# Kernel optimization log

Hardware: AMD Instinct MI355X
Metric: run time of the kernel (lower is better)

The kernel has to match this reference:

```python
"""Two layers of a Hymba-style hybrid decoder trunk with four parallel causal token mixers.

Each layer: h = RMSNorm_pre(x); one combined input projection h @ w_in whose columns are
partitioned among four mixers (256 channels each, plus a 256-wide SiLU gate per mixer):
  A  dilated sliding-window softmax attention (LongNet mixture of dilations, ALiBi bias)
  B  chunked gMLP spatial gating unit (causal 128x128 position mixing per head group)
  C  multi-scale trailing mean pooling (PoolFormer, windows 2/4/8/16) with per-group linear map
  D  multi-scale retention (RetNet) in chunkwise-recurrent form
Each branch output is multiplied by SiLU(its gate), the four are concatenated, projected by
one output projection, RMSNorm_post'ed and added to the residual.
Input  x: (BATCH, SEQ, D_MODEL) float32. Output: (BATCH, SEQ, D_MODEL).
"""
import jax, jax.numpy as jnp
from jax import lax

D_MODEL = 1024
BATCH = 8
SEQ = 4096
DEPTH = 2

HEAD_DIM = 64
N_MIXERS = 4
GROUP_WIDTH = D_MODEL // N_MIXERS
N_GROUP_HEADS = GROUP_WIDTH // HEAD_DIM
MIX_WIDTH = N_MIXERS * GROUP_WIDTH
N_IN_SLICES = 13
IN_WIDTH = N_IN_SLICES * GROUP_WIDTH
DILATED_PAIRS = ((128, 1), (512, 4), (2048, 16))
ATT_BLOCK = 128
SGU_CHUNK = 128
POOL_SIZES = (2, 4, 8, 16)
POOL_CH = GROUP_WIDTH // len(POOL_SIZES)
RET_CHUNK = 128
NORM_EPS = 1e-6


def _rms_norm(x, g):
    xf = x.astype(jnp.float32)
    y = xf * lax.rsqrt(jnp.mean(xf * xf, axis=-1, keepdims=True) + NORM_EPS)
    return (y * g.astype(jnp.float32)).astype(x.dtype)


def _layer_norm(x, g):
    xf = x.astype(jnp.float32)
    mu = jnp.mean(xf, axis=-1, keepdims=True)
    var = jnp.mean(jnp.square(xf - mu), axis=-1, keepdims=True)
    return ((xf - mu) * lax.rsqrt(var + NORM_EPS) * g.astype(jnp.float32)).astype(x.dtype)


def _alibi_slopes(n):
    return jnp.exp2(-8.0 * (jnp.arange(n, dtype=jnp.float32) + 1.0) / n)


def _dilated_branch(q, k, v, window, dil, slopes):
    """Causal dilated sliding window: query t sees t - j*dil, j = 0..window//dil.
    q,k,v: (b,h,s,hd). Returns output (b,h,s,hd) and log-sum-exp (b,h,s)."""
    b, h, s, hd = q.shape
    span = dil * ATT_BLOCK
    s_pad = -(-s // span) * span
    L = s_pad // dil
    nb = L // ATT_BLOCK

    def stride_blocks(t):
        t = jnp.pad(t, ((0, 0), (0, 0), (0, s_pad - s), (0, 0))).reshape(b, h, L, dil, hd)
        return jnp.swapaxes(t, 2, 3).reshape(b, h, dil, nb, ATT_BLOCK, hd)

    def with_prev(t):
        prev = jnp.pad(t[:, :, :, :-1], ((0, 0), (0, 0), (0, 0), (1, 0), (0, 0), (0, 0)))
        return jnp.concatenate([prev, t], axis=4)

    qb = stride_blocks(q)
    kc = with_prev(stride_blocks(k))
    vc = with_prev(stride_blocks(v))
    scores = jnp.einsum('bhrnqd,bhrnkd->bhrnqk', qb, kc).astype(jnp.float32) * (hd ** -0.5)
    qi = jnp.arange(ATT_BLOCK)[:, None]
    ki = jnp.arange(2 * ATT_BLOCK)[None, :]
    dist = qi + ATT_BLOCK - ki
    band = (dist >= 0) & (dist <= window // dil)
    valid = (jnp.arange(nb)[:, None] * ATT_BLOCK + ki - ATT_BLOCK) >= 0
    mask = band[None, :, :] & valid[:, None, :]
    bias = -slopes[:, None, None, None, None] * (dist * dil).astype(jnp.float32)
    scores = jnp.where(mask, scores + bias, -jnp.inf)
    m = jnp.max(scores, axis=-1, keepdims=True)
    p = jnp.exp(scores - m)
    den = jnp.sum(p, axis=-1, keepdims=True)
    o = jnp.einsum('bhrnqk,bhrnkd->bhrnqd', (p / den).astype(v.dtype), vc)
    lse = (m + jnp.log(den))[..., 0]

    def unstride(t):
        tail = t.shape[5:]
        t = t.reshape(b, h, dil, L, *tail)
        return jnp.swapaxes(t, 2, 3).reshape(b, h, s_pad, *tail)[:, :, :s]

    return unstride(o), unstride(lse)


def _dilated_mixture(q, k, v):
    """q,k,v: (b,h,s,hd). Branch outputs combined weighted by their softmax denominators."""
    slopes = _alibi_slopes(q.shape[1])
    outs, lses = [], []
    for window, dil in DILATED_PAIRS:
        o, lse = _dilated_branch(q, k, v, window, dil, slopes)
        outs.append(o)
        lses.append(lse)
    w = jax.nn.softmax(jnp.stack(lses), axis=0)
    o = jnp.einsum('gbhs,gbhsd->bhsd', w.astype(v.dtype), jnp.stack(outs))
    b, h, s, hd = o.shape
    return o.transpose(0, 2, 1, 3).reshape(b, s, h * hd)


def _spatial_gating(u, v, norm_g, w_s, b_s):
    """u,v: (b,s,256); w_s: (G,128,128); b_s: (G,128). Causal within 128-position chunks."""
    b, s, _ = u.shape
    v = _layer_norm(v, norm_g)
    nc = s // SGU_CHUNK
    v = v.reshape(b, nc, SGU_CHUNK, N_GROUP_HEADS, HEAD_DIM)
    causal = jnp.tril(jnp.ones((SGU_CHUNK, SGU_CHUNK), dtype=bool))
    w = jnp.where(causal, w_s, 0.0)
    mixed = jnp.einsum('gts,bcsgd->bctgd', w, v) + b_s.T[:, :, None]
    return u * mixed.reshape(b, s, GROUP_WIDTH)


def _multiscale_pool(xc, pool_w, pool_scale):
    """xc: (b,s,256) split into 4 groups; trailing mean over p positions minus the token."""
    b, s, _ = xc.shape
    xg = xc.reshape(b, s, len(POOL_SIZES), POOL_CH)
    csum = jnp.pad(lax.cumsum(xg.astype(jnp.float32), axis=1), ((0, 0), (1, 0), (0, 0), (0, 0)))
    t = jnp.arange(s)
    pooled = []
    for g, p in enumerate(POOL_SIZES):
        lo = jnp.maximum(t + 1 - p, 0)
        win_sum = csum[:, 1:, g] - csum[:, lo, g]
        cnt = jnp.minimum(t + 1, p).astype(jnp.float32)
        pooled.append(win_sum / cnt[None, :, None])
    pooled = jnp.stack(pooled, axis=2).astype(xc.dtype) - xg
    y = jnp.einsum('bsgc,gcd->bsgd', pooled, pool_w)
    return y.reshape(b, s, GROUP_WIDTH) * pool_scale


def _retention(q, k, v, norm_g):
    """Multi-scale retention, chunkwise recurrent. q,k,v: (b,s,256) -> (b,s,256)."""
    b, s, _ = q.shape
    H, C = N_GROUP_HEADS, RET_CHUNK
    n = s // C

    def chunks(t):
        return t.reshape(b, n, C, H, HEAD_DIM).transpose(0, 3, 1, 2, 4)

    q, k, v = chunks(q), chunks(k) * (HEAD_DIM ** -0.5), chunks(v)
    log_g = jnp.log(1.0 - jnp.exp2(-5.0 - jnp.arange(H, dtype=jnp.float32)))
    i = jnp.arange(C, dtype=jnp.float32)
    diff = i[:, None] - i[None, :]
    decay = jnp.where(diff >= 0, jnp.exp(log_g[:, None, None] * jnp.maximum(diff, 0.0)), 0.0)
    zeta = jnp.exp(log_g[:, None] * (C - 1 - i))
    xi = jnp.exp(log_g[:, None] * (i + 1))
    chunk_decay = jnp.exp(log_g * C)
    inner = jnp.einsum('bhnid,bhnjd->bhnij', q, k) * decay[:, None].astype(q.dtype)
    inner = jnp.einsum('bhnij,bhnje->bhnie', inner, v)
    kv = jnp.einsum('bhnjd,bhnje->nbhde', k * zeta[:, None, :, None].astype(k.dtype), v).astype(jnp.float32)

    def step(state, kv_n):
        return state * chunk_decay[None, :, None, None] + kv_n, state

    _, prev = lax.scan(step, jnp.zeros_like(kv[0]), kv)
    cross = jnp.einsum('bhnid,nbhde->bhnie', q * xi[:, None, :, None].astype(q.dtype), prev.astype(q.dtype))
    of = (inner + cross).astype(jnp.float32)
    mu = jnp.mean(of, axis=-1, keepdims=True)
    var = jnp.mean(jnp.square(of - mu), axis=-1, keepdims=True)
    on = (of - mu) * lax.rsqrt(var + NORM_EPS)
    on = on.transpose(0, 2, 3, 1, 4).reshape(b, s, GROUP_WIDTH)
    return (on * norm_g.astype(jnp.float32)).astype(v.dtype)


def _layer(x, pre_g, w_in, sgu_g, sgu_w, sgu_b, pool_w, pool_scale, ret_g, w_out, post_g):
    b, s, _ = x.shape
    h = _rms_norm(x, pre_g)
    proj = jnp.einsum('bsd,de->bse', h, w_in)
    aq, ak, av, ag, bu, bv, bg, cx, cg, dq, dk, dv, dg = jnp.split(proj, N_IN_SLICES, axis=-1)

    def heads(t):
        return t.reshape(b, s, N_GROUP_HEADS, HEAD_DIM).transpose(0, 2, 1, 3)

    ya = _dilated_mixture(heads(aq), heads(ak), heads(av))
    yb = _spatial_gating(bu, bv, sgu_g, sgu_w, sgu_b)
    yc = _multiscale_pool(cx, pool_w, pool_scale)
    yd = _retention(dq, dk, dv, ret_g)
    y = jnp.concatenate([ya * jax.nn.silu(ag), yb * jax.nn.silu(bg),
                         yc * jax.nn.silu(cg), yd * jax.nn.silu(dg)], axis=-1)
    y = jnp.einsum('bse,ed->bsd', y, w_out)
    return x + _rms_norm(y, post_g).astype(x.dtype)


def setup_inputs(seed: int = 0) -> dict:
    key = jax.random.key(seed)
    ks = jax.random.split(key, 12)
    f32 = jnp.float32
    nrm = lambda k, shape: jax.random.normal(k, shape, f32)
    return {
        "x": nrm(ks[0], (BATCH, SEQ, D_MODEL)),
        "pre_g": 1.0 + 0.05 * nrm(ks[1], (DEPTH, D_MODEL)),
        "w_in": nrm(ks[2], (DEPTH, D_MODEL, IN_WIDTH)) * D_MODEL ** -0.5,
        "sgu_g": 1.0 + 0.05 * nrm(ks[3], (DEPTH, GROUP_WIDTH)),
        "sgu_w": nrm(ks[4], (DEPTH, N_GROUP_HEADS, SGU_CHUNK, SGU_CHUNK)) * SGU_CHUNK ** -0.5,
        "sgu_b": 1.0 + 0.05 * nrm(ks[5], (DEPTH, N_GROUP_HEADS, SGU_CHUNK)),
        "pool_w": nrm(ks[6], (DEPTH, len(POOL_SIZES), POOL_CH, POOL_CH)) * POOL_CH ** -0.5,
        "pool_scale": 1.0 + 0.1 * nrm(ks[7], (DEPTH, GROUP_WIDTH)),
        "ret_g": 1.0 + 0.05 * nrm(ks[8], (DEPTH, GROUP_WIDTH)),
        "w_out": nrm(ks[9], (DEPTH, MIX_WIDTH, D_MODEL)) * MIX_WIDTH ** -0.5,
        "post_g": 1.0 + 0.05 * nrm(ks[10], (DEPTH, D_MODEL)),
    }


def reference(x, pre_g, w_in, sgu_g, sgu_w, sgu_b, pool_w, pool_scale, ret_g, w_out, post_g):
    for l in range(DEPTH):
        x = _layer(x, pre_g[l], w_in[l], sgu_g[l], sgu_w[l], sgu_b[l], pool_w[l],
                   pool_scale[l], ret_g[l], w_out[l], post_g[l])
    return x
```

## Files before the change

### kernel.hip

```cpp
#include <hip/hip_runtime.h>
#include <hip/hip_cooperative_groups.h>
#include <cstdio>
#include <cstdint>
namespace cg = cooperative_groups;
namespace pg8 {
#define PG8_LAS __attribute__((address_space(3)))
typedef unsigned short bf16_t;
typedef short bf16x8 __attribute__((ext_vector_type(8)));
typedef float f32x4 __attribute__((ext_vector_type(4)));
typedef unsigned u32x4 __attribute__((ext_vector_type(4)));
constexpr int BM = 256, BK = 64, HALF = 128, HTB = HALF * BK * 2  , STAGE_BYTES = 8 * HTB, NXCD = 8, WGM = 8;

__host__ __device__ __forceinline__ int lds_byte(int r, int c) { const int st = (r >> 4) * 2 + (c >> 5), rr = r & 15, cc = c & 31, ob = rr * 64 + cc * 2; return st * 1024 + (ob ^ (((ob >> 9) & 1) << 5)); }
__host__ __device__ __forceinline__ void stage_rc(int b, int& R, int& C) { const int st = b / 1024, sb = b % 1024, swz = sb ^ (((sb >> 9) & 1) << 5); R = (st >> 1) * 16 + swz / 64; C = (st & 1) * 32 + (swz % 64) / 2; }
__host__ __device__ __forceinline__ int perm32(int rho) { const int n = rho >> 4, i = rho & 15; return 8 * (i >> 2) + 4 * n + (i & 3); }

struct Unit { int pm, pn; };
struct Gemm { const bf16_t* A; const bf16_t* Bt; int M, N, K; };

struct StaticOrder {
    int nM, nN, nwg, G, c;
    __host__ __device__ void init(int M, int N, int G_, int c_) { nM = M / BM; nN = N / BM; nwg = nM * nN; G = G_; c = c_; }
    __host__ __device__ bool next(int i, Unit& u) const {
        const long L = (long)i * G + c; if (L >= nwg) return false;
        int wgid = (int)L; { const int q = nwg / NXCD, r = nwg % NXCD, xcd = wgid % NXCD, off = wgid / NXCD; wgid = (xcd < r ? xcd * (q + 1) : r * (q + 1) + (xcd - r) * q) + off; }
        const int nig = WGM * nN, gid = wgid / nig, fm = gid * WGM, gsz = (nM - fm) < WGM ? (nM - fm) : WGM;
        u.pm = fm + ((wgid % nig) % gsz); u.pn = (wgid % nig) / gsz; return true;
    }
    __device__ __forceinline__ void a_ready(const Unit&) const {}
    __device__ __forceinline__ void done(const Unit&) const {}
};

__device__ __forceinline__ unsigned cvt_pk_bf16(float lo, float hi) { unsigned r; asm volatile("v_cvt_pk_bf16_f32 %0, %1, %2" : "=v"(r) : "v"(lo), "v"(hi)); return r; }
__device__ __forceinline__ float silu_f(float x) { return x / (1.0f + __expf(-x)); }
struct EpiOut {
    static constexpr bool PERM = true, AFTER_DRAIN = false;
    bf16_t* O; int ldc; unsigned gate_mask;
    __device__ __forceinline__ void operator()(const f32x4 (&acc)[2][2][4][2], const Unit& u, int wr, int wc, int fr, int fq) const {
        const int row0 = u.pm * BM + wr * 64 + fr; const int col0 = u.pn * BM + wc * 32 + 8 * fq;
        const bool gate = (gate_mask >> u.pn) & 1u;
#pragma unroll
        for (int ai = 0; ai < 2; ++ai)
#pragma unroll
            for (int m = 0; m < 4; ++m) { bf16_t* rowp = O + (size_t)(row0 + ai * HALF + m * 16) * ldc + col0;
#pragma unroll
                for (int bj = 0; bj < 2; ++bj) { f32x4 v0 = acc[ai][bj][m][0], v1 = acc[ai][bj][m][1];
                    if (gate) { v0 = (f32x4){silu_f(v0[0]), silu_f(v0[1]), silu_f(v0[2]), silu_f(v0[3])}; v1 = (f32x4){silu_f(v1[0]), silu_f(v1[1]), silu_f(v1[2]), silu_f(v1[3])}; }
                    u32x4 w; w.x = cvt_pk_bf16(v0[0], v0[1]); w.y = cvt_pk_bf16(v0[2], v0[3]); w.z = cvt_pk_bf16(v1[0], v1[1]); w.w = cvt_pk_bf16(v1[2], v1[3]);
                    *(u32x4*)(rowp + bj * HALF) = w; } }
    }
};
template <class Epi, class Sched, bool ALIGN_EPI = false, bool SP2 = false>
__device__ __forceinline__ void gemm_phase(PG8_LAS unsigned char* lds, const Gemm g, const Sched& S, const Epi& E) {
    const int tid = threadIdx.x, wid = __builtin_amdgcn_readfirstlane(tid >> 6), lane = tid & 63, wr = wid >> 2, wc = wid & 3, fr = lane & 15, fq = lane >> 4;
    const int K = g.K, nt = K / BK;
    unsigned voffA[2], voffB[2];
#pragma unroll
    for (int i = 0; i < 2; ++i) { int R, C; stage_rc(tid * 16 + i * 8192, R, C); const int Rb = Epi::PERM ? ((R & ~31) + perm32(R & 31)) : R;
        voffA[i] = (unsigned)(R * K + C) * 2u; voffB[i] = (unsigned)(Rb * K + C) * 2u; }
    const size_t kstep = (size_t)(BK * 2);
    const size_t hstep = (size_t)HALF * K * 2;
    const size_t tstep = 2 * hstep;
    const unsigned ldsw = (unsigned)wid * 1024u;
    const int aoff = lds_byte(wr * 64 + fr, fq * 8), boff = lds_byte(wc * 32 + fr, fq * 8);
#define PG8_SA(b, h) (((b) * 2 + (h)) * HTB)
#define PG8_SB(b, h) ((4 + (b) * 2 + (h)) * HTB)
#define PG8_STAGE(bufoff, gbase, voff) do { _Pragma("unroll") for (int _i = 0; _i < 2; ++_i) \
        __builtin_amdgcn_global_load_lds((const unsigned*)((const char*)(gbase) + (voff)[_i]), (PG8_LAS unsigned*)(lds + (bufoff) + ldsw + _i * 8192), 16, 0, 0); } while (0)
#define PG8_LDA(dst, b, h) do { _Pragma("unroll") for (int m = 0; m < 4; ++m) _Pragma("unroll") for (int k = 0; k < 2; ++k) dst[m][k] = *(const PG8_LAS bf16x8*)(lds + PG8_SA(b, h) + aoff + m * 2048 + k * 1024); } while (0)
#define PG8_LDB(dst, b, h) do { _Pragma("unroll") for (int n = 0; n < 2; ++n) _Pragma("unroll") for (int k = 0; k < 2; ++k) dst[n][k] = *(const PG8_LAS bf16x8*)(lds + PG8_SB(b, h) + boff + n * 2048 + k * 1024); } while (0)
#define PG8_MMA(ai, bj, At, Bt) do { __builtin_amdgcn_s_setprio(1); _Pragma("unroll") for (int m = 0; m < 4; ++m) _Pragma("unroll") for (int n = 0; n < 2; ++n) _Pragma("unroll") for (int k = 0; k < 2; ++k) \
        acc[ai][bj][m][n] = __builtin_amdgcn_mfma_f32_16x16x32_bf16(Bt[n][k], At[m][k], acc[ai][bj][m][n], 0, 0, 0); __builtin_amdgcn_s_setprio(0); } while (0)
#define PG8_WAIT_V(n) asm volatile("s_waitcnt vmcnt(" #n ")" ::: "memory")
#define PG8_WAIT_L(n) asm volatile("s_waitcnt lgkmcnt(" #n ")" ::: "memory")
#define PG8_BAR __builtin_amdgcn_s_barrier()
#define PG8_SCHED __builtin_amdgcn_sched_barrier(0)
    Unit cur, nxt; int ui = 0;
    if (!S.next(0, cur)) return;
    f32x4 acc[2][2][4][2];
#pragma unroll
    for (int a = 0; a < 2; ++a)
#pragma unroll
        for (int b = 0; b < 2; ++b)
#pragma unroll
            for (int m = 0; m < 4; ++m)
#pragma unroll
                for (int n = 0; n < 2; ++n) acc[a][b][m][n] = (f32x4){0.f, 0.f, 0.f, 0.f};
    bf16x8 At[4][2], B0[2][2], B1[2][2];
    const char* cA = (const char*)g.A + (size_t)cur.pm * tstep; const char* cB = (const char*)g.Bt + (size_t)cur.pn * tstep;
    S.a_ready(cur);
    if constexpr (SP2) {
        PG8_STAGE(PG8_SB(0, 0), cB, voffB); PG8_STAGE(PG8_SB(0, 1), cB + hstep, voffB); PG8_STAGE(PG8_SA(0, 0), cA, voffA); PG8_STAGE(PG8_SA(0, 1), cA + hstep, voffA);
        if (wr == 1) PG8_BAR;
        PG8_WAIT_V(2); PG8_BAR;
        PG8_STAGE(PG8_SB(1, 0), cB + kstep, voffB); PG8_STAGE(PG8_SA(1, 0), cA + kstep, voffA); PG8_STAGE(PG8_SB(1, 1), cB + hstep + kstep, voffB);
        PG8_WAIT_V(6); PG8_BAR;
    } else {
        PG8_STAGE(PG8_SB(0, 0), cB, voffB); PG8_STAGE(PG8_SA(0, 0), cA, voffA); PG8_STAGE(PG8_SB(0, 1), cB + hstep, voffB); PG8_STAGE(PG8_SA(0, 1), cA + hstep, voffA);
        if (wr == 1) PG8_BAR;
        PG8_WAIT_V(4); PG8_BAR;
        PG8_STAGE(PG8_SB(1, 0), cB + kstep, voffB); PG8_STAGE(PG8_SA(1, 0), cA + kstep, voffA); PG8_STAGE(PG8_SB(1, 1), cB + hstep + kstep, voffB);
        PG8_WAIT_V(6); PG8_BAR;
    }
    for (;;) {
        const bool has_next = S.next(ui + 1, nxt);
        const char* nA = has_next ? (const char*)g.A + (size_t)nxt.pm * tstep : cA; const char* nB = has_next ? (const char*)g.Bt + (size_t)nxt.pn * tstep : cB;
        for (int t = 0; t < nt; t += 2) {
            const bool last = (t == nt - 2);
            const char* a1 = cA + (size_t)(t + 1) * kstep;
            const char* a2 = last ? nA : cA + (size_t)(t + 2) * kstep; const char* b2 = last ? nB : cB + (size_t)(t + 2) * kstep;
            const char* a3 = a2 + kstep; const char* b3 = b2 + kstep;
            if (last && has_next) S.a_ready(nxt);
            if constexpr (SP2) {
            PG8_LDB(B0, 0, 0); PG8_LDB(B1, 0, 1); PG8_SCHED; PG8_LDA(At, 0, 0); PG8_STAGE(PG8_SA(1, 1), a1 + hstep, voffA);
            PG8_WAIT_V(8); PG8_WAIT_L(0); PG8_BAR; PG8_MMA(0, 0, At, B0); PG8_MMA(0, 1, At, B1); PG8_BAR; PG8_SCHED;
            PG8_LDA(At, 0, 1); PG8_STAGE(PG8_SB(0, 0), b2, voffB); PG8_STAGE(PG8_SB(0, 1), b2 + hstep, voffB); PG8_STAGE(PG8_SA(0, 0), a2, voffA);
            PG8_WAIT_V(8); PG8_WAIT_L(0); PG8_BAR; PG8_MMA(1, 0, At, B0); PG8_MMA(1, 1, At, B1); PG8_BAR; PG8_SCHED;
            PG8_LDB(B0, 1, 0); PG8_LDB(B1, 1, 1); PG8_SCHED; PG8_LDA(At, 1, 0); PG8_STAGE(PG8_SA(0, 1), a2 + hstep, voffA);
            PG8_WAIT_V(8); PG8_WAIT_L(0); PG8_BAR; PG8_MMA(0, 0, At, B0); PG8_MMA(0, 1, At, B1); PG8_BAR; PG8_SCHED;
            PG8_LDA(At, 1, 1); PG8_STAGE(PG8_SB(1, 0), b3, voffB); PG8_STAGE(PG8_SB(1, 1), b3 + hstep, voffB); PG8_STAGE(PG8_SA(1, 0), a3, voffA);
            PG8_WAIT_V(8); PG8_WAIT_L(0); PG8_BAR; PG8_MMA(1, 0, At, B0); PG8_MMA(1, 1, At, B1); PG8_BAR; PG8_SCHED;
            } else {
            PG8_LDB(B0, 0, 0); PG8_SCHED; PG8_LDA(At, 0, 0); PG8_STAGE(PG8_SA(1, 1), a1 + hstep, voffA);
            PG8_WAIT_L(8); PG8_BAR; PG8_WAIT_L(0); PG8_MMA(0, 0, At, B0); PG8_BAR; PG8_SCHED;
            PG8_LDB(B1, 0, 1); PG8_STAGE(PG8_SB(0, 0), b2, voffB);
            PG8_BAR; PG8_WAIT_L(0); PG8_MMA(0, 1, At, B1); PG8_BAR;
            PG8_LDA(At, 0, 1); PG8_STAGE(PG8_SA(0, 0), a2, voffA);
            PG8_BAR; PG8_WAIT_L(0); PG8_MMA(1, 0, At, B0); PG8_BAR; PG8_SCHED;
            PG8_STAGE(PG8_SB(0, 1), b2 + hstep, voffB);
            PG8_WAIT_V(6); PG8_BAR; PG8_MMA(1, 1, At, B1); PG8_BAR;
            PG8_LDB(B0, 1, 0); PG8_SCHED; PG8_LDA(At, 1, 0); PG8_STAGE(PG8_SA(0, 1), a2 + hstep, voffA);
            PG8_WAIT_L(8); PG8_BAR; PG8_WAIT_L(0); PG8_MMA(0, 0, At, B0); PG8_BAR; PG8_SCHED;
            PG8_LDB(B1, 1, 1); PG8_STAGE(PG8_SB(1, 0), b3, voffB);
            PG8_BAR; PG8_WAIT_L(0); PG8_MMA(0, 1, At, B1); PG8_BAR;
            PG8_LDA(At, 1, 1); PG8_STAGE(PG8_SA(1, 0), a3, voffA);
            PG8_BAR; PG8_WAIT_L(0); PG8_MMA(1, 0, At, B0); PG8_BAR; PG8_SCHED;
            PG8_STAGE(PG8_SB(1, 1), b3 + hstep, voffB);
            PG8_WAIT_V(6); PG8_BAR; PG8_MMA(1, 1, At, B1); PG8_BAR;
            }
        }
        if constexpr (ALIGN_EPI) { if (wr == 0) PG8_BAR; }
        if constexpr (!Epi::AFTER_DRAIN) { E(acc, cur, wr, wc, fr, fq); S.done(cur); }
        if (!has_next) break;
#pragma unroll
        for (int a = 0; a < 2; ++a)
#pragma unroll
            for (int b = 0; b < 2; ++b)
#pragma unroll
                for (int m = 0; m < 4; ++m)
#pragma unroll
                    for (int n = 0; n < 2; ++n) acc[a][b][m][n] = (f32x4){0.f, 0.f, 0.f, 0.f};
        cur = nxt; cA = nA; cB = nB; ++ui;
        if constexpr (ALIGN_EPI) { if (wr == 1) PG8_BAR; }
    }
    PG8_WAIT_V(0);
    if constexpr (!ALIGN_EPI) { if (wr == 0) PG8_BAR; }
    PG8_BAR;
    if constexpr (Epi::AFTER_DRAIN) { E.fused(acc, cur, wr, wc, fr, fq, lds, wid, lane); S.done(cur); }
#undef PG8_SA
#undef PG8_SB
#undef PG8_STAGE
#undef PG8_LDA
#undef PG8_LDB
#undef PG8_MMA
#undef PG8_WAIT_V
#undef PG8_WAIT_L
#undef PG8_BAR
#undef PG8_SCHED
}
}
#define LAS __attribute__((address_space(3)))
typedef unsigned short bf16;
typedef unsigned v4u __attribute__((ext_vector_type(4)));
typedef unsigned v2u __attribute__((ext_vector_type(2)));
typedef float f32x4 __attribute__((ext_vector_type(4)));
constexpr int SEQ = 4096, BATCH = 8, DM = 1024, M = BATCH * SEQ, NIN = 3328, DEPTH = 2;
constexpr float EPS = 1e-6f;
constexpr float LOG2E = 1.4426950408889634f;
constexpr float QSCALE = 0.125f * LOG2E;
constexpr int C_AQ = 0, C_AK = 256, C_AV = 512, C_AG = 768, C_BU = 1024, C_BV = 1280, C_BG = 1536, C_CX = 1792, C_CG = 2048, C_DQ = 2304, C_DK = 2560, C_DV = 2816, C_DG = 3072;
constexpr size_t MiB = 1u << 20;
constexpr size_t WS_WIN = 0, WS_WOUT = 13 * MiB, WS_SMALL = 17 * MiB, WS_XB = 18 * MiB, WS_PROJ = 82 * MiB, WS_Y = 290 * MiB, WS_Z = 354 * MiB, WS_OG = 418 * MiB, WS_LSE = 466 * MiB, WS_KV = 468 * MiB, WS_R0 = 484 * MiB, WS_CTL = 490 * MiB, WS_PREV = 491 * MiB, WS_END = 499 * MiB;
constexpr size_t R0_PPART = 0, R0_Y = 4 * MiB, R0_H = R0_Y + 65536, R0_ZPART = 5 * MiB;
constexpr int R0_KC = 32, R0_KCZ = 8;
constexpr int LDS_BYTES = 147456;
constexpr size_t WS_SGUWB = WS_SMALL + 704 * 1024, WS_PWT = WS_SMALL + 960 * 1024;
constexpr int P_PREG = 0, P_SGUG = 2048, P_SGUW = 2560, P_SGUB = 133632, P_POOLW = 134656, P_POOLS = 167424, P_RETG = 167936, P_POSTG = 168448, P_END = 170496;

__device__ __forceinline__ float bf2f(unsigned short u) { return __uint_as_float(((unsigned)u) << 16); }
__device__ __forceinline__ unsigned f2bf(float f) { unsigned u = __float_as_uint(f); return (u + 0x7fffu + ((u >> 16) & 1u)) >> 16; }
__device__ __forceinline__ unsigned pk2(float lo, float hi) { return f2bf(lo) | (f2bf(hi) << 16); }
__device__ __forceinline__ float wave_sum(float v) {
#pragma unroll
    for (int o = 1; o < 64; o <<= 1) v += __shfl_xor(v, o);
    return v;
}
#define LDS_WAIT() asm volatile("s_waitcnt lgkmcnt(0)" ::: "memory")

struct Params { const float* in[11]; float* out; unsigned char* ws; };

__device__ __forceinline__ void p0_transpose_item(const float* W, int K, int N, bf16* WT, const float* rs, int col_mode, LAS float* scr, int item, int lane) {
    const int nblk = N / 32, kb = item / nblk, nb = item % nblk, k0 = 64 * kb, n0 = 32 * nb;
    float cs = 1.f;
    if (col_mode) { const int n = n0 + (lane & 31); if (n < 256) cs = QSCALE; else if (n >= C_DK && n < C_DK + 256) cs = 0.125f; }
#pragma unroll 8
    for (int i = 0; i < 32; ++i) { const int kk = 2 * i + (lane >> 5); float v = W[(size_t)(k0 + kk) * N + n0 + (lane & 31)] * cs; if (rs) v *= rs[k0 + kk]; scr[kk * 33 + (lane & 31)] = v; }
    LDS_WAIT(); asm volatile("" ::: "memory");
    const int c = lane & 7;
#pragma unroll
    for (int j = 0; j < 4; ++j) { const int n = (lane >> 3) + 8 * j; const LAS float* s = scr + (8 * c) * 33 + n;
        v4u o; o.x = pk2(s[0 * 33], s[1 * 33]); o.y = pk2(s[2 * 33], s[3 * 33]); o.z = pk2(s[4 * 33], s[5 * 33]); o.w = pk2(s[6 * 33], s[7 * 33]);
        *(v4u*)(WT + (size_t)(n0 + n) * K + k0 + 8 * c) = o; }
    LDS_WAIT(); asm volatile("" ::: "memory");
}

__device__ __forceinline__ void rms_row_to_bf16(const float* xrow, bf16* orow, int lane, float* h0row = nullptr, const float* pgn = nullptr) {
    const f32x4* xr = (const f32x4*)xrow + lane;
    f32x4 v[4]; float s = 0.f;
#pragma unroll
    for (int j = 0; j < 4; ++j) { v[j] = xr[64 * j]; s += (v[j].x * v[j].x + v[j].y * v[j].y) + (v[j].z * v[j].z + v[j].w * v[j].w); }
    const float rstd = 1.f / sqrtf(wave_sum(s) * (1.f / DM) + EPS);
    v2u* o8 = (v2u*)orow + lane;
#pragma unroll
    for (int j = 0; j < 4; ++j) { v2u w; w.x = pk2(v[j].x * rstd, v[j].y * rstd); w.y = pk2(v[j].z * rstd, v[j].w * rstd); o8[64 * j] = w; }
    if (h0row) {
#pragma unroll
        for (int j = 0; j < 4; ++j) *((f32x4*)h0row + lane + 64 * j) = v[j] * rstd * *((const f32x4*)pgn + lane + 64 * j); }
}

__device__ __forceinline__ void post_row_z(const float* xres, const f32x4 (&z)[4], const float* pg, float* orow, bf16* xbrow, int lane, float* h0row, const float* pgn) {
    const f32x4* xr = (const f32x4*)xres + lane; const f32x4* gr = (const f32x4*)pg + lane;
    float s = 0.f;
#pragma unroll
    for (int j = 0; j < 4; ++j) s += (z[j].x * z[j].x + z[j].y * z[j].y) + (z[j].z * z[j].z + z[j].w * z[j].w);
    const float rstd = 1.f / sqrtf(wave_sum(s) * (1.f / DM) + EPS);
    f32x4 xn[4]; float s2 = 0.f;
#pragma unroll
    for (int j = 0; j < 4; ++j) { const f32x4 x = xr[64 * j], g = gr[64 * j]; xn[j] = x + z[j] * rstd * g; s2 += (xn[j].x * xn[j].x + xn[j].y * xn[j].y) + (xn[j].z * xn[j].z + xn[j].w * xn[j].w); }
    f32x4* o = (f32x4*)orow + lane;
#pragma unroll
    for (int j = 0; j < 4; ++j) o[64 * j] = xn[j];
    if (xbrow) {
        const float r2 = 1.f / sqrtf(wave_sum(s2) * (1.f / DM) + EPS);
        v2u* o8 = (v2u*)xbrow + lane;
#pragma unroll
        for (int j = 0; j < 4; ++j) { v2u w; w.x = pk2(xn[j].x * r2, xn[j].y * r2); w.y = pk2(xn[j].z * r2, xn[j].w * r2); o8[64 * j] = w; }
        if (h0row) {
#pragma unroll
            for (int j = 0; j < 4; ++j) *((f32x4*)h0row + lane + 64 * j) = xn[j] * r2 * *((const f32x4*)pgn + lane + 64 * j); }
    }
}
__device__ __forceinline__ void post_row(const float* xres, const bf16* zrow, const float* r0z  , const float* pg, float* orow, bf16* xbrow, int lane, float* h0row, const float* pgn) {
    f32x4 z[4];
    if (r0z) {
#pragma unroll
        for (int j = 0; j < 4; ++j) { f32x4 a = (f32x4){0.f, 0.f, 0.f, 0.f};
#pragma unroll
            for (int kc = 0; kc < R0_KCZ; ++kc) a += *((const f32x4*)(r0z + (size_t)kc * 8 * DM) + lane + 64 * j);
            z[j] = a; }
    } else {
        const v2u* zr = (const v2u*)zrow + lane;
#pragma unroll
        for (int j = 0; j < 4; ++j) { const v2u w = zr[64 * j]; z[j] = (f32x4){bf2f((unsigned short)(w.x & 0xffff)), bf2f((unsigned short)(w.x >> 16)), bf2f((unsigned short)(w.y & 0xffff)), bf2f((unsigned short)(w.y >> 16))}; }
    }
    post_row_z(xres, z, pg, orow, xbrow, lane, h0row, pgn);
}

__device__ __forceinline__ float rdl(float v, int l) { return __int_as_float(__builtin_amdgcn_readlane(__float_as_int(v), l)); }
template <int NB  >
__device__ __forceinline__ void r0_dot_task(const float* h, const float* W, int N, float* part, int task, int nchunks, int lane) {
    const int ch = task % nchunks, kc = task / nchunks, n0 = ch * 64;
    float acc[8];
#pragma unroll
    for (int b = 0; b < 8; ++b) acc[b] = 0.f;
#pragma unroll 1
    for (int sb = 0; sb < NB; ++sb) { const int k0 = (kc * NB + sb) * 32;
        float hv[4], w[32];
#pragma unroll
        for (int i = 0; i < 4; ++i) { const int idx = lane + 64 * i; hv[i] = h[(idx >> 5) * DM + k0 + (idx & 31)]; }
#pragma unroll
        for (int kk = 0; kk < 32; ++kk) w[kk] = W[(size_t)(k0 + kk) * N + n0 + lane];
#pragma unroll
        for (int kk = 0; kk < 32; ++kk)
#pragma unroll
            for (int b = 0; b < 8; ++b) acc[b] += rdl(hv[b >> 1], (b & 1) * 32 + kk) * w[kk]; }
#pragma unroll
    for (int b = 0; b < 8; ++b) part[((size_t)kc * 8 + b) * N + n0 + lane] = acc[b];
}
using pg8::silu_f;
__device__ __forceinline__ void r0_mix(const float* ppart, float* y0, int b, const float* sgu_g, const float* sgu_w, const float* sgu_b, const float* ret_g, LAS float* P, int tid) {
#pragma unroll 2
    for (int n = tid; n < NIN; n += 512) { float a = 0.f;
#pragma unroll
        for (int kc = 0; kc < R0_KC; ++kc) a += ppart[((size_t)kc * 8 + b) * NIN + n];
        P[n] = a; }
    __syncthreads();
    if (tid < 64) { const int lane = tid;
        float sm = 0.f;
#pragma unroll
        for (int i = 0; i < 4; ++i) sm += P[C_BV + lane + 64 * i];
        const float mean = wave_sum(sm) * (1.f / 256.f); float sq = 0.f;
#pragma unroll
        for (int i = 0; i < 4; ++i) { const float d = P[C_BV + lane + 64 * i] - mean; sq += d * d; }
        const float rstd = 1.f / sqrtf(wave_sum(sq) * (1.f / 256.f) + EPS);
#pragma unroll 1
        for (int i = 0; i < 4; ++i) { const int c = lane + 64 * i;
            y0[b * DM + c] = P[C_AV + c] * silu_f(P[C_AG + c]);
            const float mixed = sgu_w[(size_t)i * 16384] * ((P[C_BV + c] - mean) * rstd * sgu_g[c]) + sgu_b[i * 128];
            y0[b * DM + 256 + c] = P[C_BU + c] * mixed * silu_f(P[C_BG + c]);
            y0[b * DM + 512 + c] = 0.f;
            const float cc = wave_sum(P[C_DQ + c] * P[C_DK + c]) * 0.125f; const float of = cc * P[C_DV + c];
            const float mu = wave_sum(of) * (1.f / 64.f); const float d0 = of - mu; const float var = wave_sum(d0 * d0) * (1.f / 64.f);
            y0[b * DM + 768 + c] = d0 / sqrtf(var + EPS) * ret_g[c] * silu_f(P[C_DG + c]); } }
    __syncthreads();
}

__device__ __forceinline__ void na_attn(const bf16* proj, bf16* y, int gw, int NGW, int lane) {
    for (int task = gw; task < M * 4; task += NGW) {
        const int m = task >> 2, h = task & 3, t = m & (SEQ - 1);
        const float q = bf2f(proj[(size_t)m * NIN + C_AQ + h * 64 + lane]);
        const float slope2 = exp2f(-2.0f * (h + 1)) * LOG2E;
        float mr = -INFINITY, l = 0.f, o = 0.f;
        for (int g = 0; g < 3; ++g) { const int dil = 1 << (2 * g);
            for (int j = 0; j <= 128; ++j) { const int tk = t - j * dil; if (tk < 0) break;
                const size_t row = (size_t)(m - j * dil) * NIN;
                const float kd = bf2f(proj[row + C_AK + h * 64 + lane]), vd = bf2f(proj[row + C_AV + h * 64 + lane]);
                const float s = wave_sum(q * kd) - slope2 * (float)(j * dil);
                const float mn = fmaxf(mr, s), corr = exp2f(mr - mn), pp = exp2f(s - mn);
                l = l * corr + pp; o = o * corr + pp * vd; mr = mn; } }
        const float gate = bf2f(proj[(size_t)m * NIN + C_AG + h * 64 + lane]);
        y[(size_t)m * DM + h * 64 + lane] = (bf16)f2bf(o / l * gate);
    }
}
__device__ __forceinline__ void na_sgu(const bf16* proj, bf16* y, const float* sgu_g, const float* sgu_w, const float* sgu_b, int gw, int NGW, int lane) {
    for (int m = gw; m < M; m += NGW) {
        const int t = m & 127; const size_t base = (size_t)(m - t);
        float acc[4] = {0.f, 0.f, 0.f, 0.f}; float gg[4];
#pragma unroll
        for (int i = 0; i < 4; ++i) gg[i] = sgu_g[lane + 64 * i];
        for (int s = 0; s <= t; ++s) { float v[4]; float sm = 0.f;
#pragma unroll
            for (int i = 0; i < 4; ++i) { v[i] = bf2f(proj[(base + s) * NIN + C_BV + lane + 64 * i]); sm += v[i]; }
            const float mean = wave_sum(sm) * (1.f / 256.f); float sq = 0.f;
#pragma unroll
            for (int i = 0; i < 4; ++i) { v[i] -= mean; sq += v[i] * v[i]; }
            const float rstd = 1.f / sqrtf(wave_sum(sq) * (1.f / 256.f) + EPS);
#pragma unroll
            for (int i = 0; i < 4; ++i) acc[i] += sgu_w[(size_t)i * 16384 + t * 128 + s] * (v[i] * rstd * gg[i]); }
#pragma unroll
        for (int i = 0; i < 4; ++i) { const float mixed = acc[i] + sgu_b[i * 128 + t];
            const float u = bf2f(proj[(size_t)m * NIN + C_BU + lane + 64 * i]), gate = bf2f(proj[(size_t)m * NIN + C_BG + lane + 64 * i]);
            y[(size_t)m * DM + 256 + lane + 64 * i] = (bf16)f2bf(u * mixed * gate); }
    }
}
__device__ __forceinline__ void na_pool(const bf16* proj, bf16* y, const float* pool_w, const float* pool_scale, int gw, int NGW, int lane) {
    for (int task = gw; task < M * 4; task += NGW) {
        const int m = task >> 2, g = task & 3, t = m & (SEQ - 1), p = 2 << g;
        const int cnt = (t + 1 < p) ? (t + 1) : p; float sum = 0.f;
        for (int j = 0; j < cnt; ++j) sum += bf2f(proj[(size_t)(m - j) * NIN + C_CX + g * 64 + lane]);
        const float pooled = sum / (float)cnt - bf2f(proj[(size_t)m * NIN + C_CX + g * 64 + lane]);
        float o = 0.f;
        for (int c = 0; c < 64; ++c) o += __shfl(pooled, c) * pool_w[(size_t)g * 4096 + c * 64 + lane];
        const float gate = bf2f(proj[(size_t)m * NIN + C_CG + g * 64 + lane]);
        y[(size_t)m * DM + 512 + g * 64 + lane] = (bf16)f2bf(o * pool_scale[g * 64 + lane] * gate);
    }
}
__device__ __forceinline__ void na_ret(const bf16* proj, bf16* y, const float* ret_g, LAS float* part, int bh, int tid) {
    const int b = bh >> 2, h = bh & 3, e = tid & 63, dg = tid >> 6;
    const float g = 1.0f - exp2f(-5.0f - (float)h);
    float S[8];
#pragma unroll
    for (int i = 0; i < 8; ++i) S[i] = 0.f;
    const float rg = ret_g[h * 64 + e];
    for (int t0 = 0; t0 < SEQ; t0 += 8) {
        for (int tt = 0; tt < 8; ++tt) { const size_t row = ((size_t)b * SEQ + t0 + tt) * NIN;
            const float ve = bf2f(proj[row + C_DV + h * 64 + e]); float pr = 0.f;
#pragma unroll
            for (int i = 0; i < 8; ++i) { const float kd = bf2f(proj[row + C_DK + h * 64 + dg * 8 + i]), qd = bf2f(proj[row + C_DQ + h * 64 + dg * 8 + i]);
                S[i] = g * S[i] + kd * ve; pr += qd * S[i]; }
            part[(tt * 8 + dg) * 64 + e] = pr; }
        __syncthreads();
        { const int tt = dg; float o = 0.f;
#pragma unroll
          for (int d8 = 0; d8 < 8; ++d8) o += part[(tt * 8 + d8) * 64 + e];
          const float mean = wave_sum(o) * (1.f / 64.f); const float dv = o - mean; const float var = wave_sum(dv * dv) * (1.f / 64.f);
          const float on = dv / sqrtf(var + EPS) * rg;
          const size_t m = (size_t)b * SEQ + t0 + tt;
          const float gate = bf2f(proj[m * NIN + C_DG + h * 64 + e]);
          y[m * DM + 768 + h * 64 + e] = (bf16)f2bf(on * gate); }
        __syncthreads();
    }
}

#define XB_TMO      128
#define XB_XCNT(j)  (256  + 64 * (j))
#define XB_XSUB(j)  (1280 + 64 * (j))
#define XB_XGEN(j)  (2304 + 64 * (j))
#define XB_TOP      3328
#define XB_TOPGEN   3392
#define XCD_BAR_WORDS 3456
#define XB_SPIN_CAP (1u << 18)

__device__ __forceinline__ unsigned xb_ld(unsigned* p)              { return __hip_atomic_load(p, __ATOMIC_RELAXED, __HIP_MEMORY_SCOPE_AGENT); }
__device__ __forceinline__ unsigned xb_add(unsigned* p, unsigned v) { return __hip_atomic_fetch_add(p, v, __ATOMIC_RELAXED, __HIP_MEMORY_SCOPE_AGENT); }
__device__ __forceinline__ unsigned xb_xcc_id() { return (unsigned)__builtin_amdgcn_s_getreg((3 << 11) | 20) & 0xFu; }
#define XB_SPIN(cond, bar) do { unsigned _sp = 0; while (cond) { __builtin_amdgcn_s_sleep(1); \
    if ((++_sp & 255u) == 0u) { if (xb_ld(&(bar)[XB_TMO])) break; if (_sp > XB_SPIN_CAP) { atomicAdd(&(bar)[XB_TMO], 1u); break; } } } } while (0)

struct XcdBarrier {
    unsigned* bar; unsigned x;
    volatile LAS unsigned* st;
};

__device__ __forceinline__ XcdBarrier xcd_barrier_post(unsigned* bar, volatile LAS unsigned* st) {
    XcdBarrier b; b.bar = bar; b.x = xb_xcc_id(); b.st = st;
    if (threadIdx.x == 0) (void)xb_add(&bar[XB_XCNT(b.x)], 1u);
    return b;
}
__device__ __forceinline__ void xcd_barrier_complete(unsigned* bar, unsigned x, unsigned& nloc, unsigned& nx) {
    const unsigned G = gridDim.x * gridDim.y * gridDim.z;
    unsigned sum, cnt, mine, sp = 0u;
    for (;;) {
        sum = 0u; cnt = 0u; mine = 0u;
#pragma unroll
        for (unsigned j = 0; j < 16; ++j) { const unsigned c = xb_ld(&bar[XB_XCNT(j)]); sum += c; cnt += (c > 0u) ? 1u : 0u; mine = (j == x) ? c : mine; }
        if (sum == G) break;
        __builtin_amdgcn_s_sleep(1);
        if ((++sp & 255u) == 0u) { if (xb_ld(&bar[XB_TMO])) break; if (sp > XB_SPIN_CAP) { atomicAdd(&bar[XB_TMO], 1u); break; } }
    }
    nloc = mine > 0u ? mine : 1u; nx = cnt > 0u ? cnt : 1u;
}

__device__ __forceinline__ void xcd_barrier(const XcdBarrier& b) {
    asm volatile("s_waitcnt vmcnt(0)" ::: "memory");
    __syncthreads();
    if (threadIdx.x == 0) {
        unsigned* bar = b.bar;
        __builtin_amdgcn_s_waitcnt(0);
        unsigned nloc = b.st[0], nx = b.st[1];
        if (nloc == 0u) { xcd_barrier_complete(bar, b.x, nloc, nx); b.st[0] = nloc; b.st[1] = nx; }
        const unsigned old = xb_add(&bar[XB_XSUB(b.x)], 1u);
        const unsigned gen = old / nloc;
        if (old + 1u == (gen + 1u) * nloc) {
            __builtin_amdgcn_fence(__ATOMIC_RELEASE, "agent");
            asm volatile("s_waitcnt vmcnt(0)" ::: "memory");
            const unsigned og = xb_add(&bar[XB_TOP], 1u);
            const unsigned tg = og / nx;
            if (og + 1u == (tg + 1u) * nx) xb_add(&bar[XB_TOPGEN], 1u);
            else XB_SPIN(xb_ld(&bar[XB_TOPGEN]) == tg, bar);
            __builtin_amdgcn_fence(__ATOMIC_ACQUIRE, "agent");
            xb_add(&bar[XB_XGEN(b.x)], 1u);
            asm volatile("s_waitcnt vmcnt(0)" ::: "memory");
        } else {
            XB_SPIN(xb_ld(&bar[XB_XGEN(b.x)]) == gen, bar);
            __builtin_amdgcn_fence(__ATOMIC_ACQUIRE, "agent");
            asm volatile("s_waitcnt vmcnt(0)" ::: "memory");
        }
    }
    __syncthreads();
}


typedef short bf16x8 __attribute__((ext_vector_type(8)));
typedef float f32x16 __attribute__((ext_vector_type(16)));
typedef float f32x2 __attribute__((ext_vector_type(2)));
typedef __bf16 bf16x2_t __attribute__((ext_vector_type(2)));
__device__ __forceinline__ unsigned cvtpk(float lo, float hi) { f32x2 v = {lo, hi}; return __builtin_bit_cast(unsigned, __builtin_convertvector(v, bf16x2_t)); }
#define MFMA32(a, b, c) __builtin_amdgcn_mfma_f32_32x32x16_bf16((a), (b), (c), 0, 0, 0)
#define PACK8(x, s) __builtin_bit_cast(bf16x8, (v4u){cvtpk((x)[8 * (s)], (x)[8 * (s) + 1]), cvtpk((x)[8 * (s) + 2], (x)[8 * (s) + 3]), cvtpk((x)[8 * (s) + 4], (x)[8 * (s) + 5]), cvtpk((x)[8 * (s) + 6], (x)[8 * (s) + 7])})
__device__ __forceinline__ int crow(int reg, int h) { return (reg & 3) + 8 * (reg >> 2) + 4 * h; }
__device__ __forceinline__ int keyperm(int k) { return (k & ~12) | ((k & 4) << 1) | ((k & 8) >> 1); }
constexpr int KP = 144;
__device__ __forceinline__ int vt_off(int d, int kp, int VP) { return d * VP + ((((kp >> 3) ^ ((d >> 3) & 7))) << 4) + ((kp & 7) << 1); }
__device__ __forceinline__ void vt_write8(LAS unsigned char* Vt, int VP, int c  , int kp, v4u v) {
    LAS unsigned char* base = Vt + (((kp >> 3) ^ c) << 4) + ((kp & 7) << 1) + (8 * c) * VP;
    *(LAS unsigned short*)(base + 0 * VP) = (unsigned short)(v.x & 0xffff); *(LAS unsigned short*)(base + 1 * VP) = (unsigned short)(v.x >> 16);
    *(LAS unsigned short*)(base + 2 * VP) = (unsigned short)(v.y & 0xffff); *(LAS unsigned short*)(base + 3 * VP) = (unsigned short)(v.y >> 16);
    *(LAS unsigned short*)(base + 4 * VP) = (unsigned short)(v.z & 0xffff); *(LAS unsigned short*)(base + 5 * VP) = (unsigned short)(v.z >> 16);
    *(LAS unsigned short*)(base + 6 * VP) = (unsigned short)(v.w & 0xffff); *(LAS unsigned short*)(base + 7 * VP) = (unsigned short)(v.w >> 16);
}

__device__ __forceinline__ void attn_unit(const bf16* proj, bf16* og, float* lse, int u, LAS unsigned char* L, int tid) {
    const int lane = tid & 63, wave = tid >> 6;
    const int w16 = u & 15; int t = u >> 4; const int g = t % 3; t /= 3; const int h = t & 3, b = t >> 2;
    const int dil = 1 << (2 * g), res = w16 & (dil - 1), qb = w16 >> (2 * g), Q0 = qb * 256;
    constexpr int VP = 784;
    LAS unsigned char* Kimg = L; LAS unsigned char* Vt = L + 384 * KP;
    const size_t rowbase = (size_t)b * SEQ;
#pragma unroll
    for (int it = 0; it < 6; ++it) { const int idx = tid + it * 512; const int key = idx >> 3, c = idx & 7, i = Q0 - 128 + key;
        if (i >= 0) { const bf16* src = proj + (rowbase + (size_t)i * dil + res) * NIN + h * 64 + c * 8;
            const v4u kv = *(const v4u*)(src + C_AK), vv = *(const v4u*)(src + C_AV);
            *(LAS v4u*)(Kimg + key * KP + c * 16) = kv;
            vt_write8(Vt, VP, c, keyperm(key), vv); } }
    __syncthreads();
    {
        const int r = lane & 31, hh = lane >> 5, wave_u = __builtin_amdgcn_readfirstlane(tid >> 6);
        const size_t qrow = rowbase + (size_t)(Q0 + 32 * wave + r) * dil + res;
        bf16x8 qf[4];
#pragma unroll
        for (int s = 0; s < 4; ++s) qf[s] = *(const bf16x8*)(proj + qrow * NIN + C_AQ + h * 64 + 16 * s + 8 * hh);
        const float slope2 = exp2f(-2.0f * (float)(h + 1)) * LOG2E * (float)dil;
        const int jt0 = (Q0 == 0 && wave_u < 4) ? 4 - wave_u : 0;
        float mx = -INFINITY, l = 0.f;
        f32x16 O[2];
#pragma unroll
        for (int i = 0; i < 16; ++i) { O[0][i] = 0.f; O[1][i] = 0.f; }
        const LAS unsigned char* kb = Kimg + (32 * wave + r) * KP + 16 * hh;
#pragma unroll 1
        for (int jt = jt0; jt < 5; ++jt) {
            f32x16 acc;
#pragma unroll
            for (int i = 0; i < 16; ++i) acc[i] = 0.f;
#pragma unroll
            for (int s = 0; s < 4; ++s) { const bf16x8 kf = *(const LAS bf16x8*)(kb + jt * (32 * KP) + 32 * s); acc = MFMA32(kf, qf[s], acc); }
            const float bq = slope2 * (float)(128 + r - 32 * jt); float tmax = -INFINITY;
#pragma unroll
            for (int i = 0; i < 16; ++i) { const int kk = crow(i, hh); float v = acc[i] - bq + slope2 * (float)kk;
                if (jt == 0 && kk < r) v = -INFINITY; if (jt == 4 && kk > r) v = -INFINITY; acc[i] = v; tmax = fmaxf(tmax, v); }
            tmax = fmaxf(tmax, __shfl_xor(tmax, 32));
            const float mn = fmaxf(mx, tmax), corr = __builtin_amdgcn_exp2f(mx - mn);
            l *= corr;
#pragma unroll
            for (int i = 0; i < 16; ++i) { O[0][i] *= corr; O[1][i] *= corr; }
#pragma unroll
            for (int i = 0; i < 16; ++i) { const float pv = __builtin_amdgcn_exp2f(acc[i] - mn); acc[i] = pv; l += pv; }
            mx = mn;
            const int T = wave + jt;
#pragma unroll
            for (int s = 0; s < 2; ++s) { const bf16x8 pf = PACK8(acc, s);
#pragma unroll
                for (int dt = 0; dt < 2; ++dt) { const int d = 32 * dt + r, G = 4 * T + 2 * s + hh;
                    const bf16x8 vf = *(const LAS bf16x8*)(Vt + d * VP + ((G ^ ((d >> 3) & 7)) << 4)); O[dt] = MFMA32(vf, pf, O[dt]); } }
        }
        l += __shfl_xor(l, 32);
        const float inv = 1.0f / l;
        bf16* orow = og + ((size_t)g * M + qrow) * 256 + h * 64;
#pragma unroll
        for (int dt = 0; dt < 2; ++dt)
#pragma unroll
            for (int i4 = 0; i4 < 4; ++i4) { v2u w; w.x = cvtpk(O[dt][4 * i4] * inv, O[dt][4 * i4 + 1] * inv); w.y = cvtpk(O[dt][4 * i4 + 2] * inv, O[dt][4 * i4 + 3] * inv);
                *(v2u*)(orow + 32 * dt + 8 * i4 + 4 * hh) = w; }
        if (hh == 0) lse[((size_t)g * M + qrow) * 4 + h] = mx + __builtin_amdgcn_logf(l);
    }
    __syncthreads();
}
__device__ __forceinline__ void attn_combine(const bf16* proj, const bf16* og, const float* lse, bf16* y, int gtid, int gthreads) {
    for (int idx = gtid; idx < M * 32; idx += gthreads) { const int row = idx >> 5, hc = idx & 31, h = hc >> 3, c = hc & 7;
        const float l0 = lse[(size_t)row * 4 + h], l1 = lse[((size_t)M + row) * 4 + h], l2 = lse[((size_t)2 * M + row) * 4 + h];
        const float mx = fmaxf(l0, fmaxf(l1, l2)); float w0 = __builtin_amdgcn_exp2f(l0 - mx), w1 = __builtin_amdgcn_exp2f(l1 - mx), w2 = __builtin_amdgcn_exp2f(l2 - mx);
        const float inv = 1.0f / (w0 + w1 + w2); w0 *= inv; w1 *= inv; w2 *= inv;
        const size_t off = (size_t)row * 256 + h * 64 + c * 8;
        const v4u a0 = *(const v4u*)(og + off), a1 = *(const v4u*)(og + (size_t)M * 256 + off), a2 = *(const v4u*)(og + (size_t)2 * M * 256 + off);
        const v4u gt = *(const v4u*)(proj + (size_t)row * NIN + C_AG + h * 64 + c * 8);
        v4u o;
#define CMB(f) { const float e0 = (w0 * bf2f((unsigned short)(a0.f & 0xffff)) + w1 * bf2f((unsigned short)(a1.f & 0xffff)) + w2 * bf2f((unsigned short)(a2.f & 0xffff))) * bf2f((unsigned short)(gt.f & 0xffff)); \
                 const float e1 = (w0 * bf2f((unsigned short)(a0.f >> 16)) + w1 * bf2f((unsigned short)(a1.f >> 16)) + w2 * bf2f((unsigned short)(a2.f >> 16))) * bf2f((unsigned short)(gt.f >> 16)); o.f = cvtpk(e0, e1); }
        CMB(x) CMB(y) CMB(z) CMB(w)
#undef CMB
        *(v4u*)(y + (size_t)row * DM + h * 64 + c * 8) = o; }
}

__device__ __forceinline__ void retkv_pair(const bf16* proj, float* kvT, int pair, LAS unsigned char* L, int tid) {
    const int half = tid >> 8, t256 = tid & 255, lane = tid & 63, w4 = (tid >> 6) & 3;
    const int uu = pair * 2 + half, n = uu & 31, h = (uu >> 5) & 3, b = uu >> 7;
    constexpr int VP = 272;
    LAS unsigned char* Vt = L + half * (2 * 64 * VP); LAS unsigned char* Kz = Vt + 64 * VP;
    const float lg2 = __builtin_amdgcn_logf(1.0f - exp2f(-5.0f - (float)h));
    const size_t row0 = (size_t)b * SEQ + n * 128;
#pragma unroll
    for (int it = 0; it < 4; ++it) { const int idx = t256 + it * 256, j = idx >> 3, c = idx & 7;
        const bf16* src = proj + (row0 + j) * NIN + h * 64 + c * 8;
        const v4u kv = *(const v4u*)(src + C_DK), vv = *(const v4u*)(src + C_DV);
        const float z = __builtin_amdgcn_exp2f(lg2 * (float)(127 - j));
        v4u kz; kz.x = cvtpk(bf2f((unsigned short)(kv.x & 0xffff)) * z, bf2f((unsigned short)(kv.x >> 16)) * z); kz.y = cvtpk(bf2f((unsigned short)(kv.y & 0xffff)) * z, bf2f((unsigned short)(kv.y >> 16)) * z);
        kz.z = cvtpk(bf2f((unsigned short)(kv.z & 0xffff)) * z, bf2f((unsigned short)(kv.z >> 16)) * z); kz.w = cvtpk(bf2f((unsigned short)(kv.w & 0xffff)) * z, bf2f((unsigned short)(kv.w >> 16)) * z);
        vt_write8(Kz, VP, c, j, kz); vt_write8(Vt, VP, c, j, vv); }
    __syncthreads();
    { const int r = lane & 31, hh = lane >> 5, et = w4 >> 1, dt = w4 & 1;
      f32x16 acc;
#pragma unroll
      for (int i = 0; i < 16; ++i) acc[i] = 0.f;
      const int e = 32 * et + r, d = 32 * dt + r;
#pragma unroll
      for (int ks = 0; ks < 8; ++ks) { const int G = 2 * ks + hh;
          const bf16x8 af = *(const LAS bf16x8*)(Vt + e * VP + ((G ^ ((e >> 3) & 7)) << 4));
          const bf16x8 bfr = *(const LAS bf16x8*)(Kz + d * VP + ((G ^ ((d >> 3) & 7)) << 4));
          acc = MFMA32(af, bfr, acc); }
      float* o = kvT + (size_t)uu * 4096;
#pragma unroll
      for (int i = 0; i < 16; ++i) o[(32 * et + crow(i, hh)) * 64 + d] = acc[i]; }
    __syncthreads();
}
__device__ __forceinline__ void ret_scan(const float* kvT, bf16* prev, int gtid) {
    if (gtid >= 65536) return;
    const int bh = gtid >> 11, el = (gtid & 2047) * 2, h = bh & 3;
    const float lg2 = __builtin_amdgcn_logf(1.0f - exp2f(-5.0f - (float)h)); const float cd = __builtin_amdgcn_exp2f(lg2 * 128.0f);
    f32x2 v[32];
#pragma unroll
    for (int n = 0; n < 32; ++n) v[n] = *(const f32x2*)(kvT + ((size_t)bh * 32 + n) * 4096 + el);
    f32x2 st = (f32x2){0.f, 0.f};
#pragma unroll
    for (int n = 0; n < 32; ++n) { *(unsigned*)(prev + ((size_t)bh * 32 + n) * 4096 + el) = cvtpk(st.x, st.y); st = st * cd + v[n]; }
}
__device__ __forceinline__ void ret_pair(const bf16* proj, const bf16* prev, const float* ret_g, bf16* y, int pair, LAS unsigned char* L, int tid) {
    const int half = tid >> 8, t256 = tid & 255, lane = tid & 63, w4 = (tid >> 6) & 3, w4u = __builtin_amdgcn_readfirstlane((tid >> 6) & 3);
    const int uu = pair * 2 + half, n = uu & 31, h = (uu >> 5) & 3, b = uu >> 7;
    constexpr int VP = 272;
    LAS unsigned char* Kimg = L + half * 45056; LAS unsigned char* Vt = Kimg + 128 * KP; LAS unsigned char* Pv = Vt + 64 * VP;
    const float lg2 = __builtin_amdgcn_logf(1.0f - exp2f(-5.0f - (float)h));
    const size_t row0 = (size_t)b * SEQ + n * 128;
#pragma unroll
    for (int it = 0; it < 4; ++it) { const int idx = t256 + it * 256, j = idx >> 3, c = idx & 7;
        const bf16* src = proj + (row0 + j) * NIN + h * 64 + c * 8;
        const v4u kv = *(const v4u*)(src + C_DK), vv = *(const v4u*)(src + C_DV);
        *(LAS v4u*)(Kimg + j * KP + c * 16) = kv;
        vt_write8(Vt, VP, c, keyperm(j), vv); }
    { const int e = t256 >> 2, d0 = (t256 & 3) * 16;
      const v4u* pp = (const v4u*)(prev + (size_t)uu * 4096 + e * 64 + d0);
      const v4u w0 = pp[0], w1 = pp[1];
      *(LAS v4u*)(Pv + e * KP + d0 * 2) = w0; *(LAS v4u*)(Pv + e * KP + d0 * 2 + 16) = w1; }
    __syncthreads();
    {
        const int r = lane & 31, hh = lane >> 5, il = 32 * w4 + r;
        const size_t qrow = row0 + il;
        bf16x8 qf[4];
#pragma unroll
        for (int s = 0; s < 4; ++s) qf[s] = *(const bf16x8*)(proj + qrow * NIN + C_DQ + h * 64 + 16 * s + 8 * hh);
        f32x16 O[2], C[2];
#pragma unroll
        for (int i = 0; i < 16; ++i) { O[0][i] = 0.f; O[1][i] = 0.f; C[0][i] = 0.f; C[1][i] = 0.f; }
#pragma unroll 1
        for (int T = 0; T <= w4u; ++T) {
            f32x16 acc;
#pragma unroll
            for (int i = 0; i < 16; ++i) acc[i] = 0.f;
#pragma unroll
            for (int s = 0; s < 4; ++s) { const bf16x8 kf = *(const LAS bf16x8*)(Kimg + (32 * T + r) * KP + 32 * s + 16 * hh); acc = MFMA32(kf, qf[s], acc); }
#pragma unroll
            for (int i = 0; i < 16; ++i) { const int diff = il - 32 * T - crow(i, hh); acc[i] = (diff >= 0) ? acc[i] * __builtin_amdgcn_exp2f(lg2 * (float)diff) : 0.f; }
#pragma unroll
            for (int s = 0; s < 2; ++s) { const bf16x8 pf = PACK8(acc, s);
#pragma unroll
                for (int dt = 0; dt < 2; ++dt) { const int d = 32 * dt + r, G = 4 * T + 2 * s + hh;
                    const bf16x8 vf = *(const LAS bf16x8*)(Vt + d * VP + ((G ^ ((d >> 3) & 7)) << 4)); O[dt] = MFMA32(vf, pf, O[dt]); } }
        }
#pragma unroll
        for (int dt = 0; dt < 2; ++dt)
#pragma unroll
            for (int s = 0; s < 4; ++s) { const bf16x8 pf = *(const LAS bf16x8*)(Pv + (32 * dt + r) * KP + 32 * s + 16 * hh); C[dt] = MFMA32(pf, qf[s], C[dt]); }
        const float xi = __builtin_amdgcn_exp2f(lg2 * (float)(il + 1));
        float sm = 0.f;
#pragma unroll
        for (int dt = 0; dt < 2; ++dt)
#pragma unroll
            for (int i = 0; i < 16; ++i) { O[dt][i] += xi * C[dt][i]; sm += O[dt][i]; }
        sm += __shfl_xor(sm, 32); const float mu = sm * (1.f / 64.f); float sq = 0.f;
#pragma unroll
        for (int dt = 0; dt < 2; ++dt)
#pragma unroll
            for (int i = 0; i < 16; ++i) { O[dt][i] -= mu; sq += O[dt][i] * O[dt][i]; }
        sq += __shfl_xor(sq, 32); const float rstd = 1.f / sqrtf(sq * (1.f / 64.f) + EPS);
#pragma unroll
        for (int dt = 0; dt < 2; ++dt)
#pragma unroll
            for (int i4 = 0; i4 < 4; ++i4) { const int e = 32 * dt + 8 * i4 + 4 * hh;
                const f32x4 rg = *(const f32x4*)(ret_g + h * 64 + e); const v2u gt = *(const v2u*)(proj + qrow * NIN + C_DG + h * 64 + e);
                v2u w; w.x = cvtpk(O[dt][4 * i4] * rstd * rg.x * bf2f((unsigned short)(gt.x & 0xffff)), O[dt][4 * i4 + 1] * rstd * rg.y * bf2f((unsigned short)(gt.x >> 16)));
                w.y = cvtpk(O[dt][4 * i4 + 2] * rstd * rg.z * bf2f((unsigned short)(gt.y & 0xffff)), O[dt][4 * i4 + 3] * rstd * rg.w * bf2f((unsigned short)(gt.y >> 16)));
                *(v2u*)(y + qrow * DM + 768 + h * 64 + e) = w; }
    }
    __syncthreads();
}

__device__ __forceinline__ void sgu_unit(const bf16* proj, bf16* y, const float* sgu_g, const bf16* wb  , const float* sgu_b, int u, LAS unsigned char* L, int tid) {
    const int lane = tid & 63, wave = tid >> 6;
    constexpr int VP = 272;
    LAS unsigned char* Vt = L; LAS float* stats = (LAS float*)(L + 256 * VP);
    const size_t row0 = (size_t)u * 128;
    { v2u wv[16];
#pragma unroll
      for (int i = 0; i < 16; ++i) wv[i] = *(const v2u*)(proj + (row0 + wave * 16 + i) * NIN + C_BV + 4 * lane);
#pragma unroll
      for (int i = 0; i < 16; ++i) { const int s = wave * 16 + i; const v2u w = wv[i];
        const float v0 = bf2f((unsigned short)(w.x & 0xffff)), v1 = bf2f((unsigned short)(w.x >> 16)), v2 = bf2f((unsigned short)(w.y & 0xffff)), v3 = bf2f((unsigned short)(w.y >> 16));
        const float mean = wave_sum((v0 + v1) + (v2 + v3)) * (1.f / 256.f); const float d0 = v0 - mean, d1 = v1 - mean, d2 = v2 - mean, d3 = v3 - mean;
        const float rstd = 1.f / sqrtf(wave_sum((d0 * d0 + d1 * d1) + (d2 * d2 + d3 * d3)) * (1.f / 256.f) + EPS);
        if (lane == 0) { stats[2 * s] = mean; stats[2 * s + 1] = rstd; } } }
    __syncthreads();
#pragma unroll
    for (int it = 0; it < 8; ++it) { const int idx = tid + it * 512, s = idx >> 5, c32 = idx & 31;
        const v4u w = *(const v4u*)(proj + (row0 + s) * NIN + C_BV + 8 * c32);
        const f32x4 g0 = *(const f32x4*)(sgu_g + 8 * c32), g1 = *(const f32x4*)(sgu_g + 8 * c32 + 4);
        const float mean = stats[2 * s], rstd = stats[2 * s + 1];
        v4u o; o.x = cvtpk((bf2f((unsigned short)(w.x & 0xffff)) - mean) * rstd * g0.x, (bf2f((unsigned short)(w.x >> 16)) - mean) * rstd * g0.y);
        o.y = cvtpk((bf2f((unsigned short)(w.y & 0xffff)) - mean) * rstd * g0.z, (bf2f((unsigned short)(w.y >> 16)) - mean) * rstd * g0.w);
        o.z = cvtpk((bf2f((unsigned short)(w.z & 0xffff)) - mean) * rstd * g1.x, (bf2f((unsigned short)(w.z >> 16)) - mean) * rstd * g1.y);
        o.w = cvtpk((bf2f((unsigned short)(w.w & 0xffff)) - mean) * rstd * g1.z, (bf2f((unsigned short)(w.w >> 16)) - mean) * rstd * g1.w);
        vt_write8(Vt + (c32 >> 3) * (64 * VP), VP, c32 & 7, s, o); }
    __syncthreads();
    { const int r = lane & 31, hh = lane >> 5, g = wave >> 1, dt = wave & 1, d = 32 * dt + r;
      const LAS unsigned char* vg = Vt + g * (64 * VP) + d * VP; const int sw = (d >> 3) & 7;
#pragma unroll
      for (int tt = 0; tt < 4; ++tt) { f32x16 acc;
#pragma unroll
          for (int i = 0; i < 16; ++i) acc[i] = 0.f;
          const bf16* wrow = wb + ((size_t)g * 128 + 32 * tt + r) * 128 + 8 * hh;
#pragma unroll
          for (int ks = 0; ks < 2 * (tt + 1); ++ks) { const bf16x8 af = *(const LAS bf16x8*)(vg + (((2 * ks + hh) ^ sw) << 4)); const bf16x8 bfr = *(const bf16x8*)(wrow + 16 * ks); acc = MFMA32(af, bfr, acc); }
          const int t = 32 * tt + r; const size_t row = row0 + t; const float bias = sgu_b[g * 128 + t];
#pragma unroll
          for (int i4 = 0; i4 < 4; ++i4) { const int d0 = 32 * dt + 8 * i4 + 4 * hh;
              const v2u uu = *(const v2u*)(proj + row * NIN + C_BU + g * 64 + d0), gt = *(const v2u*)(proj + row * NIN + C_BG + g * 64 + d0);
              v2u w; w.x = cvtpk((acc[4 * i4] + bias) * bf2f((unsigned short)(uu.x & 0xffff)) * bf2f((unsigned short)(gt.x & 0xffff)), (acc[4 * i4 + 1] + bias) * bf2f((unsigned short)(uu.x >> 16)) * bf2f((unsigned short)(gt.x >> 16)));
              w.y = cvtpk((acc[4 * i4 + 2] + bias) * bf2f((unsigned short)(uu.y & 0xffff)) * bf2f((unsigned short)(gt.y & 0xffff)), (acc[4 * i4 + 3] + bias) * bf2f((unsigned short)(uu.y >> 16)) * bf2f((unsigned short)(gt.y >> 16)));
              *(v2u*)(y + row * DM + 256 + g * 64 + d0) = w; } } }
    __syncthreads();
}
template <int PW>
__device__ __forceinline__ void pool_run(const bf16* src  , LAS unsigned char* dst, int tok  , int AP) {
    v4u x[PW + 7];
#pragma unroll
    for (int q = 0; q < PW + 7; ++q) { const int rel = q - (PW - 1); x[q] = (tok + rel >= 0) ? *(const v4u*)(src + (ptrdiff_t)rel * NIN) : (v4u){0u, 0u, 0u, 0u}; }
    float s[8];
#pragma unroll
    for (int c = 0; c < 8; ++c) s[c] = 0.f;
#define ADDX(q, sg) { s[0] += sg bf2f((unsigned short)(x[q].x & 0xffff)); s[1] += sg bf2f((unsigned short)(x[q].x >> 16)); s[2] += sg bf2f((unsigned short)(x[q].y & 0xffff)); s[3] += sg bf2f((unsigned short)(x[q].y >> 16)); \
                      s[4] += sg bf2f((unsigned short)(x[q].z & 0xffff)); s[5] += sg bf2f((unsigned short)(x[q].z >> 16)); s[6] += sg bf2f((unsigned short)(x[q].w & 0xffff)); s[7] += sg bf2f((unsigned short)(x[q].w >> 16)); }
#pragma unroll
    for (int q = 0; q < PW - 1; ++q) ADDX(q, +)
#pragma unroll
    for (int i = 0; i < 8; ++i) { const int q = PW - 1 + i; ADDX(q, +)
        const int cnt = (tok + i + 1 < PW) ? tok + i + 1 : PW; const float ic = 1.0f / (float)cnt; const v4u w0 = x[q];
        v4u o; o.x = cvtpk(s[0] * ic - bf2f((unsigned short)(w0.x & 0xffff)), s[1] * ic - bf2f((unsigned short)(w0.x >> 16))); o.y = cvtpk(s[2] * ic - bf2f((unsigned short)(w0.y & 0xffff)), s[3] * ic - bf2f((unsigned short)(w0.y >> 16)));
        o.z = cvtpk(s[4] * ic - bf2f((unsigned short)(w0.z & 0xffff)), s[5] * ic - bf2f((unsigned short)(w0.z >> 16))); o.w = cvtpk(s[6] * ic - bf2f((unsigned short)(w0.w & 0xffff)), s[7] * ic - bf2f((unsigned short)(w0.w >> 16)));
        *(LAS v4u*)(dst + i * AP) = o;
        ADDX(i, -) }
#undef ADDX
}
__device__ __forceinline__ void pool_unit(const bf16* proj, bf16* y, const bf16* pwt  , const float* pool_scale, int u, LAS unsigned char* L, int tid) {
    const int lane = tid & 63, wave = tid >> 6;
    constexpr int AP = 528;
    const size_t row0 = (size_t)u * 128; const int tok0 = (u & 31) * 128;
    { const int wu = __builtin_amdgcn_readfirstlane(tid >> 6), g = wu >> 1, c32 = 8 * g + (lane & 7), run = (lane >> 3) + 8 * (wu & 1), t0 = 8 * run;
      const bf16* src = proj + (row0 + t0) * NIN + C_CX + 8 * c32; LAS unsigned char* dst = L + t0 * AP + c32 * 16; const int tk = tok0 + t0;
      if (g == 0) pool_run<2>(src, dst, tk, AP); else if (g == 1) pool_run<4>(src, dst, tk, AP); else if (g == 2) pool_run<8>(src, dst, tk, AP); else pool_run<16>(src, dst, tk, AP); }
    __syncthreads();
    { const int r = lane & 31, hh = lane >> 5, g = wave >> 1, dt = wave & 1;
      bf16x8 af[4];
#pragma unroll
      for (int ks = 0; ks < 4; ++ks) af[ks] = *(const bf16x8*)(pwt + ((size_t)g * 64 + 32 * dt + r) * 64 + 16 * ks + 8 * hh);
#pragma unroll 1
      for (int tt = 0; tt < 4; ++tt) { f32x16 acc;
#pragma unroll
          for (int i = 0; i < 16; ++i) acc[i] = 0.f;
#pragma unroll
          for (int ks = 0; ks < 4; ++ks) { const bf16x8 bfr = *(const LAS bf16x8*)(L + (32 * tt + r) * AP + (g * 64 + 16 * ks + 8 * hh) * 2); acc = MFMA32(af[ks], bfr, acc); }
          const size_t row = row0 + 32 * tt + r;
#pragma unroll
          for (int i4 = 0; i4 < 4; ++i4) { const int d0 = 32 * dt + 8 * i4 + 4 * hh;
              const f32x4 sc = *(const f32x4*)(pool_scale + g * 64 + d0); const v2u gt = *(const v2u*)(proj + row * NIN + C_CG + g * 64 + d0);
              v2u w; w.x = cvtpk(acc[4 * i4] * sc.x * bf2f((unsigned short)(gt.x & 0xffff)), acc[4 * i4 + 1] * sc.y * bf2f((unsigned short)(gt.x >> 16)));
              w.y = cvtpk(acc[4 * i4 + 2] * sc.z * bf2f((unsigned short)(gt.y & 0xffff)), acc[4 * i4 + 3] * sc.w * bf2f((unsigned short)(gt.y >> 16)));
              *(v2u*)(y + row * DM + 512 + g * 64 + d0) = w; } } }
    __syncthreads();
}

#define PHASE_IDS() int tid = threadIdx.x; asm volatile("" : "+v"(tid)); const int lane = tid & 63; const int wave = __builtin_amdgcn_readfirstlane(tid >> 6); const int gw = (int)blockIdx.x * 8 + wave; (void)lane; (void)gw
#define PHASE_PTRS() unsigned char* ws = p.ws; asm volatile("" : "+s"(ws)); const float* x = p.in[0]; const float* w_in = p.in[2]; const float* w_out = p.in[9]; \
    const float* PRM = (const float*)(ws + WS_SMALL); bf16* WinT = (bf16*)(ws + WS_WIN); bf16* WoutT = (bf16*)(ws + WS_WOUT); bf16* XB = (bf16*)(ws + WS_XB); bf16* PROJ = (bf16*)(ws + WS_PROJ); \
    bf16* Y = (bf16*)(ws + WS_Y); bf16* Z = (bf16*)(ws + WS_Z); float* KVT = (float*)(ws + WS_KV); bf16* OG = (bf16*)(ws + WS_OG); float* LSE = (float*)(ws + WS_LSE); \
    float* R0P_ = (float*)(ws + WS_R0 + R0_PPART); float* R0Y_ = (float*)(ws + WS_R0 + R0_Y); float* R0Z_ = (float*)(ws + WS_R0 + R0_ZPART); float* R0H_ = (float*)(ws + WS_R0 + R0_H); (void)R0H_; \
    (void)x; (void)w_in; (void)w_out; (void)PRM; (void)WinT; (void)WoutT; (void)XB; (void)PROJ; (void)Y; (void)Z; (void)KVT; (void)OG; (void)LSE; (void)R0P_; (void)R0Y_; (void)R0Z_
__global__ void __launch_bounds__(512, 2) fwd(Params p) {
    extern __shared__ __attribute__((aligned(16))) unsigned char lds[];
    cg::grid_group grid = cg::this_grid();
    LAS unsigned char* L = (LAS unsigned char*)lds;
    const int G = gridDim.x, NGW = G * 8;
    { volatile LAS unsigned* st = (volatile LAS unsigned*)(L + 139264); if (threadIdx.x < 2) st[threadIdx.x] = 0u; }
    __syncthreads();
    const XcdBarrier bar = xcd_barrier_post((unsigned*)(p.ws + WS_CTL), (volatile LAS unsigned*)(L + 139264));
    {
        PHASE_IDS(); PHASE_PTRS();
        { float* prm = (float*)(ws + WS_SMALL);
          for (int i = (int)blockIdx.x * 512 + tid; i < P_END; i += G * 512) { float v;
              if (i < P_SGUG) v = p.in[1][i]; else if (i < P_SGUW) v = p.in[3][i - P_SGUG]; else if (i < P_SGUB) v = p.in[4][i - P_SGUW]; else if (i < P_POOLW) v = p.in[5][i - P_SGUB];
              else if (i < P_POOLS) v = p.in[6][i - P_POOLW]; else if (i < P_RETG) v = p.in[7][i - P_POOLS]; else if (i < P_POSTG) v = p.in[8][i - P_RETG]; else v = p.in[10][i - P_POSTG];
              prm[i] = v; } }
        { bf16* sw = (bf16*)(ws + WS_SGUWB); bf16* pw = (bf16*)(ws + WS_PWT);
          for (int i = (int)blockIdx.x * 512 + tid; i < 2 * 65536; i += G * 512) { const int s = i & 127, t = (i >> 7) & 127; sw[i] = (s <= t) ? (bf16)f2bf(p.in[4][i]) : (bf16)0; }
          for (int i = (int)blockIdx.x * 512 + tid; i < 2 * 16384; i += G * 512) { const int c = i & 63, d = (i >> 6) & 63, lg = i >> 12; pw[i] = (bf16)f2bf(p.in[6][(size_t)lg * 4096 + c * 64 + d]); } }
        LAS float* scr = (LAS float*)(L + wave * 16384);
        constexpr int I_IN = (DM / 64) * (NIN / 32), I_OUT = (DM / 64) * (DM / 32), I_L = I_IN + I_OUT;
        for (int it = gw; it < DEPTH * I_L; it += NGW) { const int l = it / I_L; int r = it % I_L;
            if (r < I_IN) p0_transpose_item(w_in + (size_t)l * DM * NIN, DM, NIN, WinT + (size_t)l * NIN * DM, p.in[1] + l * DM, 1, scr, r, lane);
            else p0_transpose_item(w_out + (size_t)l * DM * DM, DM, DM, WoutT + (size_t)l * DM * DM, nullptr, 0, scr, r - I_IN, lane); }
        for (int i = 0; i < M / NGW; ++i) { const int m = i * NGW + (gw + i * 257) % NGW; const bool r0 = (m & (SEQ - 1)) == 0; rms_row_to_bf16(x + (size_t)m * DM, XB + (size_t)m * DM, lane, r0 ? R0H_ + (size_t)(m >> 12) * DM : nullptr, p.in[1]); }
    }
    if (G == 0x7fffffff) grid.sync();
    xcd_barrier(bar);
#pragma unroll
    for (int l = 0; l < DEPTH; ++l) {
        { PHASE_PTRS(); pg8::Gemm g{XB, WinT + (size_t)l * NIN * DM, M, NIN, DM}; pg8::StaticOrder S; S.init(M, NIN, G, (int)blockIdx.x);
          pg8::EpiOut E{PROJ, NIN, (1u << 3) | (1u << 6) | (1u << 8) | (1u << 12)};
          pg8::gemm_phase<pg8::EpiOut, pg8::StaticOrder, true, true>((PG8_LAS unsigned char*)L, g, S, E); }
        { PHASE_IDS(); PHASE_PTRS();
          for (int task = gw; task < 52 * R0_KC; task += NGW) r0_dot_task<1>(R0H_, w_in + (size_t)l * DM * NIN, NIN, R0P_, task, 52, lane); }
        xcd_barrier(bar);
        {
            PHASE_IDS(); PHASE_PTRS();
            if ((int)blockIdx.x >= 248) r0_mix(R0P_, R0Y_, (int)blockIdx.x - 248, PRM + P_SGUG + l * 256, PRM + P_SGUW + (size_t)l * 65536, PRM + P_SGUB + l * 512, PRM + P_RETG + l * 256, (LAS float*)L, tid);
            for (int pr = (int)blockIdx.x; pr < 512; pr += G) retkv_pair(PROJ, KVT, pr, L, tid);
            for (int u = (int)blockIdx.x; u < 1536; u += G) attn_unit(PROJ, OG, LSE, u, L, tid);
            for (int u = (int)blockIdx.x; u < 256; u += G) sgu_unit(PROJ, Y, PRM + P_SGUG + l * 256, (const bf16*)(ws + WS_SGUWB) + (size_t)l * 65536, PRM + P_SGUB + l * 512, u, L, tid);
            for (int u = (int)blockIdx.x; u < 256; u += G) pool_unit(PROJ, Y, (const bf16*)(ws + WS_PWT) + (size_t)l * 16384, PRM + P_POOLS + l * 256, u, L, tid);
        }
        xcd_barrier(bar);
        { PHASE_IDS(); PHASE_PTRS(); ret_scan(KVT, (bf16*)(ws + WS_PREV), (int)blockIdx.x * 256 + tid - ((tid >= 256) ? 256 - 65536 : 0)); }
        xcd_barrier(bar);
        { PHASE_IDS(); PHASE_PTRS(); for (int pr = (int)blockIdx.x; pr < 512; pr += G) ret_pair(PROJ, (const bf16*)(ws + WS_PREV), PRM + P_RETG + l * 256, Y, pr, L, tid);
          attn_combine(PROJ, OG, LSE, Y, (int)blockIdx.x * 512 + tid, G * 512); }
        xcd_barrier(bar);
        { PHASE_PTRS(); pg8::Gemm g{Y, WoutT + (size_t)l * DM * DM, M, DM, DM}; pg8::StaticOrder S; S.init(M, DM, G, (int)blockIdx.x);
          pg8::EpiOut E{Z, DM, 0u};
          pg8::gemm_phase<pg8::EpiOut, pg8::StaticOrder, true, true>((PG8_LAS unsigned char*)L, g, S, E); }
        { PHASE_IDS(); PHASE_PTRS(); for (int task = gw; task < 16 * R0_KCZ; task += NGW) r0_dot_task<4>(R0Y_, w_out + (size_t)l * DM * DM, DM, R0Z_, task, 16, lane); }
        xcd_barrier(bar);
        { PHASE_IDS(); PHASE_PTRS(); const float* xres = (l == 0) ? x : p.out;
          for (int i = 0; i < M / NGW; ++i) { const int m = i * NGW + (gw + i * 257) % NGW; const bool r0 = (m & (SEQ - 1)) == 0;
              post_row(xres + (size_t)m * DM, Z + (size_t)m * DM, r0 ? R0Z_ + (size_t)(m >> 12) * DM : nullptr, PRM + P_POSTG + l * DM, p.out + (size_t)m * DM, (l + 1 < DEPTH) ? XB + (size_t)m * DM : nullptr, lane,
                       (r0 && l + 1 < DEPTH) ? R0H_ + (size_t)(m >> 12) * DM : nullptr, PRM + P_PREG + (l + 1 < DEPTH ? (l + 1) * DM : 0)); } }
        if (l + 1 < DEPTH) xcd_barrier(bar);
    }
}

extern "C" void kernel_launch(void* const* d_in, const int* in_sizes, int n_in, void* d_out, int out_size, void* d_ws, size_t ws_size, hipStream_t stream) {
    static int grid = 0;
    if (grid == 0) {
        if (n_in != 11 || in_sizes[0] != M * DM || out_size != M * DM || ws_size < WS_END) { fprintf(stderr, "kernel_launch: unexpected shapes (n_in %d, in0 %d, out %d, ws %zu)\n", n_in, n_in > 0 ? in_sizes[0] : -1, out_size, ws_size); grid = -1; return; }
        int dev = 0, cus = 0, per_cu = 0;
        hipGetDevice(&dev); hipDeviceGetAttribute(&cus, hipDeviceAttributeMultiprocessorCount, dev);
        if (hipFuncSetAttribute((const void*)fwd, hipFuncAttributeMaxDynamicSharedMemorySize, LDS_BYTES) != hipSuccess) { fprintf(stderr, "kernel_launch: hipFuncSetAttribute failed\n"); grid = -1; return; }
        if (hipOccupancyMaxActiveBlocksPerMultiprocessor(&per_cu, (const void*)fwd, 512, LDS_BYTES) != hipSuccess || per_cu < 1) { fprintf(stderr, "kernel_launch: occupancy query says %d\n", per_cu); per_cu = 1; }
        (void)hipGetLastError();
        grid = cus * 1;
        fprintf(stderr, "kernel_launch: cus %d per_cu %d grid %d\n", cus, per_cu, grid);
    }
    if (grid < 0) return;
    if (hipMemsetAsync((char*)d_ws + WS_CTL, 0, 65536, stream) != hipSuccess) { fprintf(stderr, "kernel_launch: memset failed\n"); return; }
    Params p{};
    for (int i = 0; i < 11; ++i) p.in[i] = (const float*)d_in[i];
    p.out = (float*)d_out; p.ws = (unsigned char*)d_ws;
    void* args[] = {&p};
    hipError_t e = hipLaunchCooperativeKernel((const void*)fwd, dim3(grid), dim3(512), args, LDS_BYTES, stream);
    if (e != hipSuccess) fprintf(stderr, "kernel_launch: cooperative launch failed: %s (grid %d)\n", hipGetErrorString(e), grid);
}
```

Measured before the change: 1.315 ms.

## Prefetch attention K/V and post-norm rows, template layers, fix grid size

The attention phase becomes a persistent loop over units that loads the next unit's K/V into registers while the current one computes. The input RMSNorm and post-norm passes prefetch the next row in registers. The layer loop is split into a template per layer with compile-time grid constants. Layer 1 rebuilds the residual from the bf16 normalized activations times a stored per-row RMS scale rather than rereading the fp32 output. These changes aim to hide global load latency and cut fp32 residual traffic, at the cost of more registers, a hardcoded 256-CU grid, and some precision loss in the residual.

```diff
diff --git a/kernel.hip b/kernel.hip
--- a/kernel.hip
+++ b/kernel.hip
@@ -52,7 +52,8 @@
 };
 template <class Epi, class Sched, bool ALIGN_EPI = false, bool SP2 = false>
 __device__ __forceinline__ void gemm_phase(PG8_LAS unsigned char* lds, const Gemm g, const Sched& S, const Epi& E) {
-    const int tid = threadIdx.x, wid = __builtin_amdgcn_readfirstlane(tid >> 6), lane = tid & 63, wr = wid >> 2, wc = wid & 3, fr = lane & 15, fq = lane >> 4;
+    int tid_ = threadIdx.x; asm volatile("" : "+v"(tid_));
+    const int tid = tid_, wid = __builtin_amdgcn_readfirstlane(tid >> 6), lane = tid & 63, wr = wid >> 2, wc = wid & 3, fr = lane & 15, fq = lane >> 4;
     const int K = g.K, nt = K / BK;
     unsigned voffA[2], voffB[2];
 #pragma unroll
@@ -180,7 +181,7 @@
 constexpr float QSCALE = 0.125f * LOG2E;
 constexpr int C_AQ = 0, C_AK = 256, C_AV = 512, C_AG = 768, C_BU = 1024, C_BV = 1280, C_BG = 1536, C_CX = 1792, C_CG = 2048, C_DQ = 2304, C_DK = 2560, C_DV = 2816, C_DG = 3072;
 constexpr size_t MiB = 1u << 20;
-constexpr size_t WS_WIN = 0, WS_WOUT = 13 * MiB, WS_SMALL = 17 * MiB, WS_XB = 18 * MiB, WS_PROJ = 82 * MiB, WS_Y = 290 * MiB, WS_Z = 354 * MiB, WS_OG = 418 * MiB, WS_LSE = 466 * MiB, WS_KV = 468 * MiB, WS_R0 = 484 * MiB, WS_CTL = 490 * MiB, WS_PREV = 491 * MiB, WS_END = 499 * MiB;
+constexpr size_t WS_WIN = 0, WS_WOUT = 13 * MiB, WS_SMALL = 17 * MiB, WS_XB = 18 * MiB, WS_PROJ = 82 * MiB, WS_Y = 290 * MiB, WS_Z = 354 * MiB, WS_OG = 418 * MiB, WS_LSE = 466 * MiB, WS_KV = 468 * MiB, WS_R0 = 484 * MiB, WS_CTL = 490 * MiB, WS_PREV = 491 * MiB, WS_RS = 499 * MiB, WS_END = 500 * MiB;
 constexpr size_t R0_PPART = 0, R0_Y = 4 * MiB, R0_H = R0_Y + 65536, R0_ZPART = 5 * MiB;
 constexpr int R0_KC = 32, R0_KCZ = 8;
 constexpr int LDS_BYTES = 147456;
@@ -203,7 +204,7 @@
     const int nblk = N / 32, kb = item / nblk, nb = item % nblk, k0 = 64 * kb, n0 = 32 * nb;
     float cs = 1.f;
     if (col_mode) { const int n = n0 + (lane & 31); if (n < 256) cs = QSCALE; else if (n >= C_DK && n < C_DK + 256) cs = 0.125f; }
-#pragma unroll 8
+#pragma unroll
     for (int i = 0; i < 32; ++i) { const int kk = 2 * i + (lane >> 5); float v = W[(size_t)(k0 + kk) * N + n0 + (lane & 31)] * cs; if (rs) v *= rs[k0 + kk]; scr[kk * 33 + (lane & 31)] = v; }
     LDS_WAIT(); asm volatile("" ::: "memory");
     const int c = lane & 7;
@@ -228,42 +229,17 @@
         for (int j = 0; j < 4; ++j) *((f32x4*)h0row + lane + 64 * j) = v[j] * rstd * *((const f32x4*)pgn + lane + 64 * j); }
 }
 
-__device__ __forceinline__ void post_row_z(const float* xres, const f32x4 (&z)[4], const float* pg, float* orow, bf16* xbrow, int lane, float* h0row, const float* pgn) {
-    const f32x4* xr = (const f32x4*)xres + lane; const f32x4* gr = (const f32x4*)pg + lane;
-    float s = 0.f;
-#pragma unroll
-    for (int j = 0; j < 4; ++j) s += (z[j].x * z[j].x + z[j].y * z[j].y) + (z[j].z * z[j].z + z[j].w * z[j].w);
-    const float rstd = 1.f / sqrtf(wave_sum(s) * (1.f / DM) + EPS);
-    f32x4 xn[4]; float s2 = 0.f;
-#pragma unroll
-    for (int j = 0; j < 4; ++j) { const f32x4 x = xr[64 * j], g = gr[64 * j]; xn[j] = x + z[j] * rstd * g; s2 += (xn[j].x * xn[j].x + xn[j].y * xn[j].y) + (xn[j].z * xn[j].z + xn[j].w * xn[j].w); }
-    f32x4* o = (f32x4*)orow + lane;
-#pragma unroll
-    for (int j = 0; j < 4; ++j) o[64 * j] = xn[j];
-    if (xbrow) {
-        const float r2 = 1.f / sqrtf(wave_sum(s2) * (1.f / DM) + EPS);
-        v2u* o8 = (v2u*)xbrow + lane;
-#pragma unroll
-        for (int j = 0; j < 4; ++j) { v2u w; w.x = pk2(xn[j].x * r2, xn[j].y * r2); w.y = pk2(xn[j].z * r2, xn[j].w * r2); o8[64 * j] = w; }
-        if (h0row) {
-#pragma unroll
-            for (int j = 0; j < 4; ++j) *((f32x4*)h0row + lane + 64 * j) = xn[j] * r2 * *((const f32x4*)pgn + lane + 64 * j); }
-    }
-}
-__device__ __forceinline__ void post_row(const float* xres, const bf16* zrow, const float* r0z  , const float* pg, float* orow, bf16* xbrow, int lane, float* h0row, const float* pgn) {
-    f32x4 z[4];
-    if (r0z) {
-#pragma unroll
-        for (int j = 0; j < 4; ++j) { f32x4 a = (f32x4){0.f, 0.f, 0.f, 0.f};
-#pragma unroll
-            for (int kc = 0; kc < R0_KCZ; ++kc) a += *((const f32x4*)(r0z + (size_t)kc * 8 * DM) + lane + 64 * j);
-            z[j] = a; }
-    } else {
-        const v2u* zr = (const v2u*)zrow + lane;
-#pragma unroll
-        for (int j = 0; j < 4; ++j) { const v2u w = zr[64 * j]; z[j] = (f32x4){bf2f((unsigned short)(w.x & 0xffff)), bf2f((unsigned short)(w.x >> 16)), bf2f((unsigned short)(w.y & 0xffff)), bf2f((unsigned short)(w.y >> 16))}; }
-    }
-    post_row_z(xres, z, pg, orow, xbrow, lane, h0row, pgn);
+__device__ __forceinline__ void unpack4(const v2u w, f32x4& o) { o = (f32x4){bf2f((unsigned short)(w.x & 0xffff)), bf2f((unsigned short)(w.x >> 16)), bf2f((unsigned short)(w.y & 0xffff)), bf2f((unsigned short)(w.y >> 16))}; }
+__device__ __forceinline__ float ssq4(const f32x4 (&v)[4]) { float s = 0.f;
+#pragma unroll
+    for (int j = 0; j < 4; ++j) s += (v[j].x * v[j].x + v[j].y * v[j].y) + (v[j].z * v[j].z + v[j].w * v[j].w);
+    return s; }
+__device__ __forceinline__ void r0z_sum(const float* r0z, int lane, f32x4 (&z)[4]) {
+#pragma unroll
+    for (int j = 0; j < 4; ++j) { asm volatile("" ::: "memory"); f32x4 a = (f32x4){0.f, 0.f, 0.f, 0.f};
+#pragma unroll
+        for (int kc = 0; kc < R0_KCZ; ++kc) a += *((const f32x4*)(r0z + (size_t)kc * 8 * DM) + lane + 64 * j);
+        z[j] = a; }
 }
 
 __device__ __forceinline__ float rdl(float v, int l) { return __int_as_float(__builtin_amdgcn_readlane(__float_as_int(v), l)); }
@@ -435,11 +411,12 @@
     asm volatile("s_waitcnt vmcnt(0)" ::: "memory");
     __syncthreads();
     if (threadIdx.x == 0) {
-        unsigned* bar = b.bar;
+        size_t z0_ = 0; asm volatile("" : "+s"(z0_)); unsigned* bar = b.bar + z0_;
+        const unsigned bx = xb_xcc_id();
         __builtin_amdgcn_s_waitcnt(0);
         unsigned nloc = b.st[0], nx = b.st[1];
-        if (nloc == 0u) { xcd_barrier_complete(bar, b.x, nloc, nx); b.st[0] = nloc; b.st[1] = nx; }
-        const unsigned old = xb_add(&bar[XB_XSUB(b.x)], 1u);
+        if (nloc == 0u) { xcd_barrier_complete(bar, bx, nloc, nx); b.st[0] = nloc; b.st[1] = nx; }
+        const unsigned old = xb_add(&bar[XB_XSUB(bx)], 1u);
         const unsigned gen = old / nloc;
         if (old + 1u == (gen + 1u) * nloc) {
             __builtin_amdgcn_fence(__ATOMIC_RELEASE, "agent");
@@ -449,10 +426,10 @@
             if (og + 1u == (tg + 1u) * nx) xb_add(&bar[XB_TOPGEN], 1u);
             else XB_SPIN(xb_ld(&bar[XB_TOPGEN]) == tg, bar);
             __builtin_amdgcn_fence(__ATOMIC_ACQUIRE, "agent");
-            xb_add(&bar[XB_XGEN(b.x)], 1u);
+            xb_add(&bar[XB_XGEN(bx)], 1u);
             asm volatile("s_waitcnt vmcnt(0)" ::: "memory");
         } else {
-            XB_SPIN(xb_ld(&bar[XB_XGEN(b.x)]) == gen, bar);
+            XB_SPIN(xb_ld(&bar[XB_XGEN(bx)]) == gen, bar);
             __builtin_amdgcn_fence(__ATOMIC_ACQUIRE, "agent");
             asm volatile("s_waitcnt vmcnt(0)" ::: "memory");
         }
@@ -480,70 +457,79 @@
     *(LAS unsigned short*)(base + 6 * VP) = (unsigned short)(v.w & 0xffff); *(LAS unsigned short*)(base + 7 * VP) = (unsigned short)(v.w >> 16);
 }
 
-__device__ __forceinline__ void attn_unit(const bf16* proj, bf16* og, float* lse, int u, LAS unsigned char* L, int tid) {
-    const int lane = tid & 63, wave = tid >> 6;
-    const int w16 = u & 15; int t = u >> 4; const int g = t % 3; t /= 3; const int h = t & 3, b = t >> 2;
-    const int dil = 1 << (2 * g), res = w16 & (dil - 1), qb = w16 >> (2 * g), Q0 = qb * 256;
+struct AttnU { int b, h, g, dil, res, Q0; };
+__device__ __forceinline__ AttnU attn_decode(int u) { AttnU a; const int w16 = u & 15; int t = u >> 4; a.g = t % 3; t /= 3; a.h = t & 3; a.b = t >> 2; a.dil = 1 << (2 * a.g); a.res = w16 & (a.dil - 1); a.Q0 = (w16 >> (2 * a.g)) * 256; return a; }
+__device__ __forceinline__ void attn_load(const bf16* proj, const AttnU& a, int tid, v4u (&pk)[6], v4u (&pv)[6]) {
+#pragma unroll
+    for (int it = 0; it < 6; ++it) { const int idx = tid + it * 512; const int key = idx >> 3, c = idx & 7, i = a.Q0 - 128 + key;
+        if (i >= 0) { const bf16* src = proj + ((size_t)a.b * SEQ + (size_t)i * a.dil + a.res) * NIN + a.h * 64 + c * 8; pk[it] = *(const v4u*)(src + C_AK); pv[it] = *(const v4u*)(src + C_AV); } }
+}
+__device__ __forceinline__ void attn_phase(const bf16* proj, bf16* og, float* lse, int u0, int ustride, int nunits, LAS unsigned char* L, int tid) {
+    const int lane = tid & 63, wave = tid >> 6, wave_u = __builtin_amdgcn_readfirstlane(tid >> 6);
     constexpr int VP = 784;
     LAS unsigned char* Kimg = L; LAS unsigned char* Vt = L + 384 * KP;
-    const size_t rowbase = (size_t)b * SEQ;
-#pragma unroll
-    for (int it = 0; it < 6; ++it) { const int idx = tid + it * 512; const int key = idx >> 3, c = idx & 7, i = Q0 - 128 + key;
-        if (i >= 0) { const bf16* src = proj + (rowbase + (size_t)i * dil + res) * NIN + h * 64 + c * 8;
-            const v4u kv = *(const v4u*)(src + C_AK), vv = *(const v4u*)(src + C_AV);
-            *(LAS v4u*)(Kimg + key * KP + c * 16) = kv;
-            vt_write8(Vt, VP, c, keyperm(key), vv); } }
-    __syncthreads();
-    {
-        const int r = lane & 31, hh = lane >> 5, wave_u = __builtin_amdgcn_readfirstlane(tid >> 6);
-        const size_t qrow = rowbase + (size_t)(Q0 + 32 * wave + r) * dil + res;
+    v4u pk[6], pv[6];
+    if (u0 < nunits) { const AttnU a0 = attn_decode(u0); attn_load(proj, a0, tid, pk, pv); }
+#pragma unroll 1
+    for (int u = u0; u < nunits; u += ustride) {
+        const AttnU a = attn_decode(u);
+        const int r = lane & 31, hh = lane >> 5;
+        const size_t rowbase = (size_t)a.b * SEQ;
+        const size_t qrow = rowbase + (size_t)(a.Q0 + 32 * wave + r) * a.dil + a.res;
         bf16x8 qf[4];
 #pragma unroll
-        for (int s = 0; s < 4; ++s) qf[s] = *(const bf16x8*)(proj + qrow * NIN + C_AQ + h * 64 + 16 * s + 8 * hh);
-        const float slope2 = exp2f(-2.0f * (float)(h + 1)) * LOG2E * (float)dil;
-        const int jt0 = (Q0 == 0 && wave_u < 4) ? 4 - wave_u : 0;
-        float mx = -INFINITY, l = 0.f;
-        f32x16 O[2];
-#pragma unroll
-        for (int i = 0; i < 16; ++i) { O[0][i] = 0.f; O[1][i] = 0.f; }
-        const LAS unsigned char* kb = Kimg + (32 * wave + r) * KP + 16 * hh;
+        for (int s = 0; s < 4; ++s) qf[s] = *(const bf16x8*)(proj + qrow * NIN + C_AQ + a.h * 64 + 16 * s + 8 * hh);
+#pragma unroll
+        for (int it = 0; it < 6; ++it) { const int idx = tid + it * 512; const int key = idx >> 3, c = idx & 7, i = a.Q0 - 128 + key;
+            if (i >= 0) { *(LAS v4u*)(Kimg + key * KP + c * 16) = pk[it]; vt_write8(Vt, VP, c, keyperm(key), pv[it]); } }
+        __syncthreads();
+        if (u + ustride < nunits) { const AttnU an = attn_decode(u + ustride); attn_load(proj, an, tid, pk, pv); }
+        {
+            const float slope2 = exp2f(-2.0f * (float)(a.h + 1)) * LOG2E * (float)a.dil;
+            const int jt0 = (a.Q0 == 0 && wave_u < 4) ? 4 - wave_u : 0;
+            float mx = -INFINITY, l = 0.f;
+            f32x16 O[2];
+#pragma unroll
+            for (int i = 0; i < 16; ++i) { O[0][i] = 0.f; O[1][i] = 0.f; }
+            const LAS unsigned char* kb = Kimg + (32 * wave + r) * KP + 16 * hh;
 #pragma unroll 1
-        for (int jt = jt0; jt < 5; ++jt) {
-            f32x16 acc;
-#pragma unroll
-            for (int i = 0; i < 16; ++i) acc[i] = 0.f;
-#pragma unroll
-            for (int s = 0; s < 4; ++s) { const bf16x8 kf = *(const LAS bf16x8*)(kb + jt * (32 * KP) + 32 * s); acc = MFMA32(kf, qf[s], acc); }
-            const float bq = slope2 * (float)(128 + r - 32 * jt); float tmax = -INFINITY;
-#pragma unroll
-            for (int i = 0; i < 16; ++i) { const int kk = crow(i, hh); float v = acc[i] - bq + slope2 * (float)kk;
-                if (jt == 0 && kk < r) v = -INFINITY; if (jt == 4 && kk > r) v = -INFINITY; acc[i] = v; tmax = fmaxf(tmax, v); }
-            tmax = fmaxf(tmax, __shfl_xor(tmax, 32));
-            const float mn = fmaxf(mx, tmax), corr = __builtin_amdgcn_exp2f(mx - mn);
-            l *= corr;
-#pragma unroll
-            for (int i = 0; i < 16; ++i) { O[0][i] *= corr; O[1][i] *= corr; }
-#pragma unroll
-            for (int i = 0; i < 16; ++i) { const float pv = __builtin_amdgcn_exp2f(acc[i] - mn); acc[i] = pv; l += pv; }
-            mx = mn;
-            const int T = wave + jt;
-#pragma unroll
-            for (int s = 0; s < 2; ++s) { const bf16x8 pf = PACK8(acc, s);
-#pragma unroll
-                for (int dt = 0; dt < 2; ++dt) { const int d = 32 * dt + r, G = 4 * T + 2 * s + hh;
-                    const bf16x8 vf = *(const LAS bf16x8*)(Vt + d * VP + ((G ^ ((d >> 3) & 7)) << 4)); O[dt] = MFMA32(vf, pf, O[dt]); } }
+            for (int jt = jt0; jt < 5; ++jt) {
+                f32x16 acc;
+#pragma unroll
+                for (int i = 0; i < 16; ++i) acc[i] = 0.f;
+#pragma unroll
+                for (int s = 0; s < 4; ++s) { const bf16x8 kf = *(const LAS bf16x8*)(kb + jt * (32 * KP) + 32 * s); acc = MFMA32(kf, qf[s], acc); }
+                const float bq = slope2 * (float)(128 + r - 32 * jt); float tmax = -INFINITY;
+#pragma unroll
+                for (int i = 0; i < 16; ++i) { const int kk = crow(i, hh); float v = acc[i] - bq + slope2 * (float)kk;
+                    if (jt == 0 && kk < r) v = -INFINITY; if (jt == 4 && kk > r) v = -INFINITY; acc[i] = v; tmax = fmaxf(tmax, v); }
+                tmax = fmaxf(tmax, __shfl_xor(tmax, 32));
+                const float mn = fmaxf(mx, tmax), corr = __builtin_amdgcn_exp2f(mx - mn);
+                l *= corr;
+#pragma unroll
+                for (int i = 0; i < 16; ++i) { O[0][i] *= corr; O[1][i] *= corr; }
+#pragma unroll
+                for (int i = 0; i < 16; ++i) { const float pvv = __builtin_amdgcn_exp2f(acc[i] - mn); acc[i] = pvv; l += pvv; }
+                mx = mn;
+                const int T = wave + jt;
+#pragma unroll
+                for (int s = 0; s < 2; ++s) { const bf16x8 pf = PACK8(acc, s);
+#pragma unroll
+                    for (int dt = 0; dt < 2; ++dt) { const int d = 32 * dt + r, G = 4 * T + 2 * s + hh;
+                        const bf16x8 vf = *(const LAS bf16x8*)(Vt + d * VP + ((G ^ ((d >> 3) & 7)) << 4)); O[dt] = MFMA32(vf, pf, O[dt]); } }
+            }
+            l += __shfl_xor(l, 32);
+            const float inv = 1.0f / l;
+            bf16* orow = og + ((size_t)a.g * M + qrow) * 256 + a.h * 64;
+#pragma unroll
+            for (int dt = 0; dt < 2; ++dt)
+#pragma unroll
+                for (int i4 = 0; i4 < 4; ++i4) { v2u w; w.x = cvtpk(O[dt][4 * i4] * inv, O[dt][4 * i4 + 1] * inv); w.y = cvtpk(O[dt][4 * i4 + 2] * inv, O[dt][4 * i4 + 3] * inv);
+                    *(v2u*)(orow + 32 * dt + 8 * i4 + 4 * hh) = w; }
+            if (hh == 0) lse[((size_t)a.g * M + qrow) * 4 + a.h] = mx + __builtin_amdgcn_logf(l);
         }
-        l += __shfl_xor(l, 32);
-        const float inv = 1.0f / l;
-        bf16* orow = og + ((size_t)g * M + qrow) * 256 + h * 64;
-#pragma unroll
-        for (int dt = 0; dt < 2; ++dt)
-#pragma unroll
-            for (int i4 = 0; i4 < 4; ++i4) { v2u w; w.x = cvtpk(O[dt][4 * i4] * inv, O[dt][4 * i4 + 1] * inv); w.y = cvtpk(O[dt][4 * i4 + 2] * inv, O[dt][4 * i4 + 3] * inv);
-                *(v2u*)(orow + 32 * dt + 8 * i4 + 4 * hh) = w; }
-        if (hh == 0) lse[((size_t)g * M + qrow) * 4 + h] = mx + __builtin_amdgcn_logf(l);
-    }
-    __syncthreads();
+        __syncthreads();
+    }
 }
 __device__ __forceinline__ void attn_combine(const bf16* proj, const bf16* og, const float* lse, bf16* y, int gtid, int gthreads) {
     for (int idx = gtid; idx < M * 32; idx += gthreads) { const int row = idx >> 5, hc = idx & 31, h = hc >> 3, c = hc & 7;
@@ -767,16 +753,98 @@
 }
 
 #define PHASE_IDS() int tid = threadIdx.x; asm volatile("" : "+v"(tid)); const int lane = tid & 63; const int wave = __builtin_amdgcn_readfirstlane(tid >> 6); const int gw = (int)blockIdx.x * 8 + wave; (void)lane; (void)gw
-#define PHASE_PTRS() unsigned char* ws = p.ws; asm volatile("" : "+s"(ws)); const float* x = p.in[0]; const float* w_in = p.in[2]; const float* w_out = p.in[9]; \
+#define PHASE_PTRS() size_t z0_ = 0; asm volatile("" : "+s"(z0_)); unsigned char* ws = p.ws + z0_;     const float* x = p.in[0]; const float* w_in = p.in[2]; const float* w_out = p.in[9]; \
     const float* PRM = (const float*)(ws + WS_SMALL); bf16* WinT = (bf16*)(ws + WS_WIN); bf16* WoutT = (bf16*)(ws + WS_WOUT); bf16* XB = (bf16*)(ws + WS_XB); bf16* PROJ = (bf16*)(ws + WS_PROJ); \
     bf16* Y = (bf16*)(ws + WS_Y); bf16* Z = (bf16*)(ws + WS_Z); float* KVT = (float*)(ws + WS_KV); bf16* OG = (bf16*)(ws + WS_OG); float* LSE = (float*)(ws + WS_LSE); \
     float* R0P_ = (float*)(ws + WS_R0 + R0_PPART); float* R0Y_ = (float*)(ws + WS_R0 + R0_Y); float* R0Z_ = (float*)(ws + WS_R0 + R0_ZPART); float* R0H_ = (float*)(ws + WS_R0 + R0_H); (void)R0H_; \
     (void)x; (void)w_in; (void)w_out; (void)PRM; (void)WinT; (void)WoutT; (void)XB; (void)PROJ; (void)Y; (void)Z; (void)KVT; (void)OG; (void)LSE; (void)R0P_; (void)R0Y_; (void)R0Z_
+template <int l>
+__device__ __forceinline__ void layer_body(const Params& p, LAS unsigned char* L, const XcdBarrier& bar) {
+    constexpr int G = 256, NGW = G * 8;
+
+        { PHASE_PTRS(); pg8::Gemm g{XB, WinT + (size_t)l * NIN * DM, M, NIN, DM}; pg8::StaticOrder S; S.init(M, NIN, G, (int)blockIdx.x);
+          pg8::EpiOut E{PROJ, NIN, (1u << 3) | (1u << 6) | (1u << 8) | (1u << 12)};
+          pg8::gemm_phase<pg8::EpiOut, pg8::StaticOrder, true, true>((PG8_LAS unsigned char*)L, g, S, E); }
+        { PHASE_IDS(); PHASE_PTRS();
+          for (int task = gw; task < 52 * R0_KC; task += NGW) r0_dot_task<1>(R0H_, w_in + (size_t)l * DM * NIN, NIN, R0P_, task, 52, lane); }
+        xcd_barrier(bar);
+        {
+            PHASE_IDS(); PHASE_PTRS();
+            if ((int)blockIdx.x >= 248) r0_mix(R0P_, R0Y_, (int)blockIdx.x - 248, PRM + P_SGUG + l * 256, PRM + P_SGUW + (size_t)l * 65536, PRM + P_SGUB + l * 512, PRM + P_RETG + l * 256, (LAS float*)L, tid);
+            for (int pr = (int)blockIdx.x; pr < 512; pr += G) retkv_pair(PROJ, KVT, pr, L, tid);
+            attn_phase(PROJ, OG, LSE, (int)blockIdx.x, G, 1536, L, tid);
+            for (int u = (int)blockIdx.x; u < 256; u += G) sgu_unit(PROJ, Y, PRM + P_SGUG + l * 256, (const bf16*)(ws + WS_SGUWB) + (size_t)l * 65536, PRM + P_SGUB + l * 512, u, L, tid);
+            for (int u = (int)blockIdx.x; u < 256; u += G) pool_unit(PROJ, Y, (const bf16*)(ws + WS_PWT) + (size_t)l * 16384, PRM + P_POOLS + l * 256, u, L, tid);
+        }
+        xcd_barrier(bar);
+        { PHASE_IDS(); PHASE_PTRS(); ret_scan(KVT, (bf16*)(ws + WS_PREV), (int)blockIdx.x * 256 + tid - ((tid >= 256) ? 256 - 65536 : 0)); }
+        xcd_barrier(bar);
+        { PHASE_IDS(); PHASE_PTRS(); for (int pr = (int)blockIdx.x; pr < 512; pr += G) ret_pair(PROJ, (const bf16*)(ws + WS_PREV), PRM + P_RETG + l * 256, Y, pr, L, tid);
+          attn_combine(PROJ, OG, LSE, Y, (int)blockIdx.x * 512 + tid, G * 512); }
+        xcd_barrier(bar);
+        { PHASE_PTRS(); pg8::Gemm g{Y, WoutT + (size_t)l * DM * DM, M, DM, DM}; pg8::StaticOrder S; S.init(M, DM, G, (int)blockIdx.x);
+          pg8::EpiOut E{Z, DM, 0u};
+          pg8::gemm_phase<pg8::EpiOut, pg8::StaticOrder, true, true>((PG8_LAS unsigned char*)L, g, S, E); }
+        { PHASE_IDS(); PHASE_PTRS(); for (int task = gw; task < 16 * R0_KCZ; task += NGW) r0_dot_task<4>(R0Y_, w_out + (size_t)l * DM * DM, DM, R0Z_, task, 16, lane); }
+        xcd_barrier(bar);
+        { PHASE_IDS(); PHASE_PTRS(); const int NR = M / NGW; float* RS = (float*)(ws + WS_RS); float* R0X = (float*)(ws + WS_RS + 262144);
+          f32x4 pg[4];
+#pragma unroll
+          for (int j = 0; j < 4; ++j) pg[j] = *((const f32x4*)(PRM + P_POSTG + l * DM) + lane + 64 * j);
+          v2u zc[4], zn[4]; f32x4 xc[4], xn_[4]; v2u bc[4], bn[4];
+          { const int m = gw % NGW;
+#pragma unroll
+            for (int j = 0; j < 4; ++j) { zc[j] = *((const v2u*)(Z + (size_t)m * DM) + lane + 64 * j);
+                if (l == 0) xc[j] = *((const f32x4*)(x + (size_t)m * DM) + lane + 64 * j); else bc[j] = *((const v2u*)(XB + (size_t)m * DM) + lane + 64 * j); } }
+#pragma unroll 1
+          for (int i = 0; i < NR; ++i) { const int m = i * NGW + (gw + i * 257) % NGW; const bool r0 = (m & (SEQ - 1)) == 0;
+              if (i + 1 < NR) { const int mn = (i + 1) * NGW + (gw + (i + 1) * 257) % NGW;
+#pragma unroll
+                  for (int j = 0; j < 4; ++j) { zn[j] = *((const v2u*)(Z + (size_t)mn * DM) + lane + 64 * j);
+                      if (l == 0) xn_[j] = *((const f32x4*)(x + (size_t)mn * DM) + lane + 64 * j); else bn[j] = *((const v2u*)(XB + (size_t)mn * DM) + lane + 64 * j); } }
+              f32x4 z[4], xv[4];
+              if (r0) r0z_sum(R0Z_ + (size_t)(m >> 12) * DM, lane, z);
+              else {
+#pragma unroll
+                  for (int j = 0; j < 4; ++j) unpack4(zc[j], z[j]); }
+              if (l == 0) {
+#pragma unroll
+                  for (int j = 0; j < 4; ++j) xv[j] = xc[j];
+              } else if (r0) {
+#pragma unroll
+                  for (int j = 0; j < 4; ++j) xv[j] = *((const f32x4*)(R0X + (size_t)(m >> 12) * DM) + lane + 64 * j);
+              } else { const float rs = RS[m];
+#pragma unroll
+                  for (int j = 0; j < 4; ++j) { unpack4(bc[j], xv[j]); xv[j] = xv[j] * rs; } }
+              const float rstd = 1.f / sqrtf(wave_sum(ssq4(z)) * (1.f / DM) + EPS);
+#pragma unroll
+              for (int j = 0; j < 4; ++j) xv[j] = xv[j] + z[j] * rstd * pg[j];
+              if (l + 1 < DEPTH) {
+                  const float q2 = wave_sum(ssq4(xv)) * (1.f / DM) + EPS; const float r2 = 1.f / sqrtf(q2);
+                  v2u* o8 = (v2u*)(XB + (size_t)m * DM) + lane;
+#pragma unroll
+                  for (int j = 0; j < 4; ++j) { v2u w; w.x = cvtpk(xv[j].x * r2, xv[j].y * r2); w.y = cvtpk(xv[j].z * r2, xv[j].w * r2); o8[64 * j] = w; }
+                  if (lane == 0) RS[m] = sqrtf(q2);
+                  if (r0) {
+#pragma unroll
+                      for (int j = 0; j < 4; ++j) { *((f32x4*)(R0X + (size_t)(m >> 12) * DM) + lane + 64 * j) = xv[j];
+                          *((f32x4*)(R0H_ + (size_t)(m >> 12) * DM) + lane + 64 * j) = xv[j] * r2 * *((const f32x4*)(PRM + P_PREG + (l + 1 < DEPTH ? l + 1 : 0) * DM) + lane + 64 * j); } }
+              } else {
+                  f32x4* o = (f32x4*)(p.out + (size_t)m * DM) + lane;
+#pragma unroll
+                  for (int j = 0; j < 4; ++j) o[64 * j] = xv[j];
+              }
+#pragma unroll
+              for (int j = 0; j < 4; ++j) { zc[j] = zn[j]; xc[j] = xn_[j]; bc[j] = bn[j]; } } }
+        if (l + 1 < DEPTH) xcd_barrier(bar);
+
+}
+
 __global__ void __launch_bounds__(512, 2) fwd(Params p) {
     extern __shared__ __attribute__((aligned(16))) unsigned char lds[];
     cg::grid_group grid = cg::this_grid();
     LAS unsigned char* L = (LAS unsigned char*)lds;
-    const int G = gridDim.x, NGW = G * 8;
+    constexpr int G = 256, NGW = G * 8;
     { volatile LAS unsigned* st = (volatile LAS unsigned*)(L + 139264); if (threadIdx.x < 2) st[threadIdx.x] = 0u; }
     __syncthreads();
     const XcdBarrier bar = xcd_barrier_post((unsigned*)(p.ws + WS_CTL), (volatile LAS unsigned*)(L + 139264));
@@ -795,43 +863,29 @@
         for (int it = gw; it < DEPTH * I_L; it += NGW) { const int l = it / I_L; int r = it % I_L;
             if (r < I_IN) p0_transpose_item(w_in + (size_t)l * DM * NIN, DM, NIN, WinT + (size_t)l * NIN * DM, p.in[1] + l * DM, 1, scr, r, lane);
             else p0_transpose_item(w_out + (size_t)l * DM * DM, DM, DM, WoutT + (size_t)l * DM * DM, nullptr, 0, scr, r - I_IN, lane); }
-        for (int i = 0; i < M / NGW; ++i) { const int m = i * NGW + (gw + i * 257) % NGW; const bool r0 = (m & (SEQ - 1)) == 0; rms_row_to_bf16(x + (size_t)m * DM, XB + (size_t)m * DM, lane, r0 ? R0H_ + (size_t)(m >> 12) * DM : nullptr, p.in[1]); }
-    }
-    if (G == 0x7fffffff) grid.sync();
+        { const int NR = M / NGW; f32x4 cur[4], nxt[4];
+          { const int m = gw % NGW;
+#pragma unroll
+            for (int j = 0; j < 4; ++j) cur[j] = *((const f32x4*)(x + (size_t)m * DM) + lane + 64 * j); }
+#pragma unroll 1
+          for (int i = 0; i < NR; ++i) { const int m = i * NGW + (gw + i * 257) % NGW;
+              if (i + 1 < NR) { const int mn = (i + 1) * NGW + (gw + (i + 1) * 257) % NGW;
+#pragma unroll
+                  for (int j = 0; j < 4; ++j) nxt[j] = *((const f32x4*)(x + (size_t)mn * DM) + lane + 64 * j); }
+              const float rstd = 1.f / sqrtf(wave_sum(ssq4(cur)) * (1.f / DM) + EPS);
+              v2u* o8 = (v2u*)(XB + (size_t)m * DM) + lane;
+#pragma unroll
+              for (int j = 0; j < 4; ++j) { v2u w; w.x = cvtpk(cur[j].x * rstd, cur[j].y * rstd); w.y = cvtpk(cur[j].z * rstd, cur[j].w * rstd); o8[64 * j] = w; }
+              if ((m & (SEQ - 1)) == 0) {
+#pragma unroll
+                  for (int j = 0; j < 4; ++j) *((f32x4*)(R0H_ + (size_t)(m >> 12) * DM) + lane + 64 * j) = cur[j] * rstd * *((const f32x4*)p.in[1] + lane + 64 * j); }
+#pragma unroll
+              for (int j = 0; j < 4; ++j) cur[j] = nxt[j]; } }
+    }
+    if (p.ws == nullptr) grid.sync();
     xcd_barrier(bar);
-#pragma unroll
-    for (int l = 0; l < DEPTH; ++l) {
-        { PHASE_PTRS(); pg8::Gemm g{XB, WinT + (size_t)l * NIN * DM, M, NIN, DM}; pg8::StaticOrder S; S.init(M, NIN, G, (int)blockIdx.x);
-          pg8::EpiOut E{PROJ, NIN, (1u << 3) | (1u << 6) | (1u << 8) | (1u << 12)};
-          pg8::gemm_phase<pg8::EpiOut, pg8::StaticOrder, true, true>((PG8_LAS unsigned char*)L, g, S, E); }
-        { PHASE_IDS(); PHASE_PTRS();
-          for (int task = gw; task < 52 * R0_KC; task += NGW) r0_dot_task<1>(R0H_, w_in + (size_t)l * DM * NIN, NIN, R0P_, task, 52, lane); }
-        xcd_barrier(bar);
-        {
-            PHASE_IDS(); PHASE_PTRS();
-            if ((int)blockIdx.x >= 248) r0_mix(R0P_, R0Y_, (int)blockIdx.x - 248, PRM + P_SGUG + l * 256, PRM + P_SGUW + (size_t)l * 65536, PRM + P_SGUB + l * 512, PRM + P_RETG + l * 256, (LAS float*)L, tid);
-            for (int pr = (int)blockIdx.x; pr < 512; pr += G) retkv_pair(PROJ, KVT, pr, L, tid);
-            for (int u = (int)blockIdx.x; u < 1536; u += G) attn_unit(PROJ, OG, LSE, u, L, tid);
-            for (int u = (int)blockIdx.x; u < 256; u += G) sgu_unit(PROJ, Y, PRM + P_SGUG + l * 256, (const bf16*)(ws + WS_SGUWB) + (size_t)l * 65536, PRM + P_SGUB + l * 512, u, L, tid);
-            for (int u = (int)blockIdx.x; u < 256; u += G) pool_unit(PROJ, Y, (const bf16*)(ws + WS_PWT) + (size_t)l * 16384, PRM + P_POOLS + l * 256, u, L, tid);
-        }
-        xcd_barrier(bar);
-        { PHASE_IDS(); PHASE_PTRS(); ret_scan(KVT, (bf16*)(ws + WS_PREV), (int)blockIdx.x * 256 + tid - ((tid >= 256) ? 256 - 65536 : 0)); }
-        xcd_barrier(bar);
-        { PHASE_IDS(); PHASE_PTRS(); for (int pr = (int)blockIdx.x; pr < 512; pr += G) ret_pair(PROJ, (const bf16*)(ws + WS_PREV), PRM + P_RETG + l * 256, Y, pr, L, tid);
-          attn_combine(PROJ, OG, LSE, Y, (int)blockIdx.x * 512 + tid, G * 512); }
-        xcd_barrier(bar);
-        { PHASE_PTRS(); pg8::Gemm g{Y, WoutT + (size_t)l * DM * DM, M, DM, DM}; pg8::StaticOrder S; S.init(M, DM, G, (int)blockIdx.x);
-          pg8::EpiOut E{Z, DM, 0u};
-          pg8::gemm_phase<pg8::EpiOut, pg8::StaticOrder, true, true>((PG8_LAS unsigned char*)L, g, S, E); }
-        { PHASE_IDS(); PHASE_PTRS(); for (int task = gw; task < 16 * R0_KCZ; task += NGW) r0_dot_task<4>(R0Y_, w_out + (size_t)l * DM * DM, DM, R0Z_, task, 16, lane); }
-        xcd_barrier(bar);
-        { PHASE_IDS(); PHASE_PTRS(); const float* xres = (l == 0) ? x : p.out;
-          for (int i = 0; i < M / NGW; ++i) { const int m = i * NGW + (gw + i * 257) % NGW; const bool r0 = (m & (SEQ - 1)) == 0;
-              post_row(xres + (size_t)m * DM, Z + (size_t)m * DM, r0 ? R0Z_ + (size_t)(m >> 12) * DM : nullptr, PRM + P_POSTG + l * DM, p.out + (size_t)m * DM, (l + 1 < DEPTH) ? XB + (size_t)m * DM : nullptr, lane,
-                       (r0 && l + 1 < DEPTH) ? R0H_ + (size_t)(m >> 12) * DM : nullptr, PRM + P_PREG + (l + 1 < DEPTH ? (l + 1) * DM : 0)); } }
-        if (l + 1 < DEPTH) xcd_barrier(bar);
-    }
+    layer_body<0>(p, L, bar);
+    layer_body<1>(p, L, bar);
 }
 
 extern "C" void kernel_launch(void* const* d_in, const int* in_sizes, int n_in, void* d_out, int out_size, void* d_ws, size_t ws_size, hipStream_t stream) {
@@ -843,7 +897,8 @@
         if (hipFuncSetAttribute((const void*)fwd, hipFuncAttributeMaxDynamicSharedMemorySize, LDS_BYTES) != hipSuccess) { fprintf(stderr, "kernel_launch: hipFuncSetAttribute failed\n"); grid = -1; return; }
         if (hipOccupancyMaxActiveBlocksPerMultiprocessor(&per_cu, (const void*)fwd, 512, LDS_BYTES) != hipSuccess || per_cu < 1) { fprintf(stderr, "kernel_launch: occupancy query says %d\n", per_cu); per_cu = 1; }
         (void)hipGetLastError();
-        grid = cus * 1;
+        grid = 256;
+        if (cus != 256) fprintf(stderr, "kernel_launch: built for a 256-CU device, found %d CUs\n", cus);
         fprintf(stderr, "kernel_launch: cus %d per_cu %d grid %d\n", cus, per_cu, grid);
     }
     if (grid < 0) return;
```

New measurement: 1.140 ms. 13.3% less time.
